# Optimization experiments

Measured on AMD Instinct MI355X. Metric: run time of the kernel, lower is better.

Reference implementation:

```python
"""One inference step of a hybrid decoder trunk (DEPTH layers) with parallel HGRN2 and RG-LRU token-mixer branches merged by per-channel sigmoid gates, followed by a SwiGLU channel mixer, all with sandwich RMSNorm.

Two request groups share the same weights:
  (i)  prompt: x_prompt (BATCH, SEQ, D_MODEL), fresh sequences at positions 0..SEQ-1.
  (ii) sample: x_sample (DEC_BATCH, DEC_SEQ, D_MODEL), positions PAST_LEN..PAST_LEN+DEC_SEQ-1,
       continuing from carried recurrent state:
       state_hgrn (DEPTH, DEC_BATCH, HG_HEADS, HG_DK, HG_DV)  HGRN2 matrix state
       state_lru  (DEPTH, DEC_BATCH, LRU_W)                    RG-LRU hidden vector
       state_conv (DEPTH, DEC_BATCH, CONV_W-1, LRU_W)          last CONV_W-1 pre-conv rows of the RG-LRU branch

returns (y_prompt, y_sample,
         new_hgrn_prompt (DEPTH, BATCH, HG_HEADS, HG_DK, HG_DV),
         new_lru_prompt  (DEPTH, BATCH, LRU_W),
         new_conv_prompt (DEPTH, BATCH, CONV_W-1, LRU_W),
         new_hgrn_sample (DEPTH, DEC_BATCH, HG_HEADS, HG_DK, HG_DV),
         new_lru_sample  (DEPTH, DEC_BATCH, LRU_W),
         new_conv_sample (DEPTH, DEC_BATCH, CONV_W-1, LRU_W))
"""
import jax, jax.numpy as jnp
from jax import lax
import numpy as np

D_MODEL = 1024
BATCH = 8
SEQ = 2048
DEPTH = 1
DEC_BATCH = 128
DEC_SEQ = 1

HG_HEADS = 8
HG_DK = 128
HG_DV = D_MODEL // HG_HEADS
HG_KW = HG_HEADS * HG_DK
HG_VW = HG_HEADS * HG_DV
HG_CHUNK = 16
LRU_W = D_MODEL
LRU_BLOCKS = 8
LRU_BW = LRU_W // LRU_BLOCKS
CONV_W = 4
LRU_C = 8.0
D_FF = ((-(-8 * D_MODEL // 3) + 255) // 256) * 256
EPS = 1e-6
_SIZES = (HG_KW, HG_KW, HG_VW, HG_VW, LRU_W, LRU_W, D_MODEL, D_MODEL)
N_IN = sum(_SIZES)


def _rmsnorm(x, g):
    xf = x.astype(jnp.float32)
    y = xf * lax.rsqrt(jnp.mean(xf * xf, axis=-1, keepdims=True) + EPS) * g.astype(jnp.float32)
    return y.astype(x.dtype)


def _gla_chunk_step(S, xs):
    qc, kc, vc, bc = xs
    C = qc.shape[1]
    causal = jnp.tril(jnp.ones((C, C), bool))[None, :, :, None, None]
    diff = bc[:, :, None] - bc[:, None, :]
    decay = jnp.exp(jnp.where(causal, diff, -jnp.inf))
    scores = jnp.einsum('bthk,bshk,btshk->btsh', qc, kc, decay)
    o = (jnp.einsum('bthk,bhkv->bthv', qc * jnp.exp(bc), S)
         + jnp.einsum('btsh,bshv->bthv', scores, vc))
    b_last = bc[:, -1]
    S_new = (jnp.exp(b_last)[..., None] * S
             + jnp.einsum('bshk,bshv->bhkv', kc * jnp.exp(b_last[:, None] - bc), vc))
    return S_new, o


def _hgrn2(q, k, v, logf, S0, chunk):
    B, T, H, K = q.shape
    V = v.shape[-1]
    n = T // chunk

    def blocks(a):
        return jnp.moveaxis(a.reshape(B, n, chunk, H, a.shape[-1]), 1, 0)

    bc = jnp.cumsum(blocks(logf), axis=2)
    S_last, o = lax.scan(_gla_chunk_step, S0, (blocks(q), blocks(k), blocks(v), bc))
    return jnp.moveaxis(o, 0, 1).reshape(B, T, H, V), S_last


def _causal_conv(x, buf, w, b):
    T = x.shape[1]
    xp = jnp.concatenate([buf.astype(x.dtype), x], axis=1)
    y = b
    for j in range(CONV_W):
        y = y + xp[:, j:j + T] * w[j]
    return y, xp[:, -(CONV_W - 1):]


def _lru_combine(l, r):
    return (l[0] * r[0], r[0] * l[1] + r[1])


def _rglru(xc, ra, ix, log_lambda, h0, fresh):
    log_a = -LRU_C * jax.nn.sigmoid(ra) * jax.nn.softplus(-log_lambda)
    a = jnp.exp(log_a)
    mult = jnp.sqrt(-jnp.expm1(2.0 * log_a))
    if fresh:
        mult = mult.at[:, 0].set(1.0)
    b = mult * (jax.nn.sigmoid(ix) * xc)
    b = b.at[:, 0].add(a[:, 0] * h0)
    _, h = lax.associative_scan(_lru_combine, (a, b), axis=1)
    return h, h[:, -1]


def _layer(x, S0, h0, cbuf, fresh, chunk, lb,
           n_mix_pre, n_mix_post, n_ffn_pre, n_ffn_post, w_in, hg_onorm,
           conv_w, conv_b, wa, ba, wx, bx, log_lambda, w_pa, w_pb, w_o, w_fi, w_fo):
    B, T, _ = x.shape
    f32 = jnp.float32
    xn = _rmsnorm(x, n_mix_pre)
    proj = xn @ w_in
    idx = [int(s) for s in np.cumsum(_SIZES)[:-1]]
    q, fp, iv, og, lx, ly, ga, gb = jnp.split(proj, idx, axis=-1)

    lbh = lb.reshape(HG_HEADS, HG_DK)
    f = lbh + (1.0 - lbh) * jax.nn.sigmoid(fp.astype(f32).reshape(B, T, HG_HEADS, HG_DK))
    logf = jnp.log(f)
    kk = 1.0 - f
    qh = jax.nn.silu(q.astype(f32)).reshape(B, T, HG_HEADS, HG_DK)
    vh = iv.astype(f32).reshape(B, T, HG_HEADS, HG_DV)
    o, S_new = _hgrn2(qh, kk, vh, logf, S0.astype(f32), chunk)
    o = o * lax.rsqrt(jnp.mean(o * o, axis=-1, keepdims=True) + EPS) * hg_onorm.astype(f32)
    o = o * jax.nn.silu(og.astype(f32).reshape(B, T, HG_HEADS, HG_DV))
    out_a = o.reshape(B, T, HG_VW).astype(x.dtype) @ w_pa

    xc, cbuf_new = _causal_conv(lx, cbuf, conv_w, conv_b)
    xb = xc.reshape(B, T, LRU_BLOCKS, LRU_BW)
    ra = (jnp.einsum('btnc,ncd->btnd', xb, wa) + ba).reshape(B, T, LRU_W).astype(f32)
    ix = (jnp.einsum('btnc,ncd->btnd', xb, wx) + bx).reshape(B, T, LRU_W).astype(f32)
    h, h_last = _rglru(xc.astype(f32), ra, ix, log_lambda.astype(f32), h0.astype(f32), fresh)
    out_b = (jax.nn.gelu(ly) * h.astype(x.dtype)) @ w_pb

    merged = jax.nn.sigmoid(ga) * out_a + jax.nn.sigmoid(gb) * out_b
    x = x + _rmsnorm(merged @ w_o, n_mix_post)

    hn = _rmsnorm(x, n_ffn_pre)
    gate, up = jnp.split(hn @ w_fi, 2, axis=-1)
    x = x + _rmsnorm((jax.nn.silu(gate) * up) @ w_fo, n_ffn_post)
    return x, S_new.astype(S0.dtype), h_last.astype(h0.dtype), cbuf_new.astype(cbuf.dtype)


def setup_inputs(seed: int = 0) -> dict:
    key = jax.random.key(seed)
    ks = jax.random.split(key, 32)
    f32 = jnp.float32

    def nrm(k, shape, scale):
        return jax.random.normal(k, shape, f32) * scale

    def gain(k, shape):
        return 1.0 + 0.05 * jax.random.normal(k, shape, f32)

    a_c = jax.random.uniform(ks[20], (DEPTH, LRU_W), f32, 0.9, 0.999)
    s = a_c ** (1.0 / LRU_C)
    log_lambda = jnp.log(s) - jnp.log1p(-s)
    return {
        "x_prompt": nrm(ks[0], (BATCH, SEQ, D_MODEL), 1.0),
        "x_sample": nrm(ks[1], (DEC_BATCH, DEC_SEQ, D_MODEL), 1.0),
        "state_hgrn": nrm(ks[2], (DEPTH, DEC_BATCH, HG_HEADS, HG_DK, HG_DV), 0.3),
        "state_lru": nrm(ks[3], (DEPTH, DEC_BATCH, LRU_W), 0.5),
        "state_conv": nrm(ks[4], (DEPTH, DEC_BATCH, CONV_W - 1, LRU_W), 1.0),
        "norm_mix_pre": gain(ks[5], (DEPTH, D_MODEL)),
        "norm_mix_post": gain(ks[6], (DEPTH, D_MODEL)),
        "norm_ffn_pre": gain(ks[7], (DEPTH, D_MODEL)),
        "norm_ffn_post": gain(ks[8], (DEPTH, D_MODEL)),
        "w_in": nrm(ks[9], (DEPTH, D_MODEL, N_IN), D_MODEL ** -0.5),
        "hg_lb_logits": nrm(ks[10], (DEPTH + 1, HG_KW), 0.5),
        "hg_out_norm": gain(ks[11], (DEPTH, HG_DV)),
        "lru_conv_w": nrm(ks[12], (DEPTH, CONV_W, LRU_W), CONV_W ** -0.5),
        "lru_conv_b": nrm(ks[13], (DEPTH, LRU_W), 0.02),
        "lru_w_a": nrm(ks[14], (DEPTH, LRU_BLOCKS, LRU_BW, LRU_BW), LRU_BW ** -0.5),
        "lru_b_a": nrm(ks[15], (DEPTH, LRU_BLOCKS, LRU_BW), 0.1),
        "lru_w_x": nrm(ks[16], (DEPTH, LRU_BLOCKS, LRU_BW, LRU_BW), LRU_BW ** -0.5),
        "lru_b_x": nrm(ks[17], (DEPTH, LRU_BLOCKS, LRU_BW), 0.1),
        "lru_log_lambda": log_lambda,
        "w_branch_a": nrm(ks[18], (DEPTH, HG_VW, D_MODEL), HG_VW ** -0.5),
        "w_branch_b": nrm(ks[19], (DEPTH, LRU_W, D_MODEL), LRU_W ** -0.5),
        "w_out": nrm(ks[21], (DEPTH, D_MODEL, D_MODEL), D_MODEL ** -0.5),
        "w_ffn_in": nrm(ks[22], (DEPTH, D_MODEL, 2 * D_FF), D_MODEL ** -0.5),
        "w_ffn_out": nrm(ks[23], (DEPTH, D_FF, D_MODEL), D_FF ** -0.5),
    }


def reference(x_prompt, x_sample, state_hgrn, state_lru, state_conv,
              norm_mix_pre, norm_mix_post, norm_ffn_pre, norm_ffn_post, w_in,
              hg_lb_logits, hg_out_norm, lru_conv_w, lru_conv_b, lru_w_a, lru_b_a,
              lru_w_x, lru_b_x, lru_log_lambda, w_branch_a, w_branch_b, w_out,
              w_ffn_in, w_ffn_out):
    lb_all = jnp.cumsum(jax.nn.softmax(hg_lb_logits.astype(jnp.float32), axis=0), axis=0)
    yp, ys = x_prompt, x_sample
    hg_p, lru_p, cv_p, hg_s, lru_s, cv_s = [], [], [], [], [], []
    for l in range(DEPTH):
        lp = (norm_mix_pre[l], norm_mix_post[l], norm_ffn_pre[l], norm_ffn_post[l], w_in[l],
              hg_out_norm[l], lru_conv_w[l], lru_conv_b[l], lru_w_a[l], lru_b_a[l],
              lru_w_x[l], lru_b_x[l], lru_log_lambda[l], w_branch_a[l], w_branch_b[l],
              w_out[l], w_ffn_in[l], w_ffn_out[l])
        S0p = jnp.zeros((BATCH, HG_HEADS, HG_DK, HG_DV), state_hgrn.dtype)
        h0p = jnp.zeros((BATCH, LRU_W), state_lru.dtype)
        c0p = jnp.zeros((BATCH, CONV_W - 1, LRU_W), state_conv.dtype)
        yp, a1, a2, a3 = _layer(yp, S0p, h0p, c0p, True, HG_CHUNK, lb_all[l], *lp)
        ys, b1, b2, b3 = _layer(ys, state_hgrn[l], state_lru[l], state_conv[l], False,
                                ys.shape[1], lb_all[l], *lp)
        hg_p.append(a1); lru_p.append(a2); cv_p.append(a3)
        hg_s.append(b1); lru_s.append(b2); cv_s.append(b3)
    return (yp, ys, jnp.stack(hg_p), jnp.stack(lru_p), jnp.stack(cv_p),
            jnp.stack(hg_s), jnp.stack(lru_s), jnp.stack(cv_s))
```

## Files before the change

### kernel.hip

```cpp
#include <hip/hip_runtime.h>
#include <hip/hip_cooperative_groups.h>
#include <cstdio>
namespace cg = cooperative_groups;

#define LAS __attribute__((address_space(3)))
typedef unsigned short bf16_t;
typedef short bf16x8 __attribute__((ext_vector_type(8)));
typedef short s16x4 __attribute__((ext_vector_type(4)));
typedef float f32x4 __attribute__((ext_vector_type(4)));
typedef float f32x2 __attribute__((ext_vector_type(2)));
typedef unsigned u32x4 __attribute__((ext_vector_type(4)));
typedef unsigned u32x2 __attribute__((ext_vector_type(2)));
#define DI __device__ __forceinline__

constexpr int MP = 16384, MS = 128, MR = MP + MS, MT = 16640;
constexpr int DM = 1024, TSEQ = 2048, NBATCH = 8, DFF = 2816, NFI = 5632;
constexpr float EPS = 1e-6f;
constexpr int NTHREADS = 512;

constexpr size_t O_Y = 0, O_HGP = 16908288, O_LRUP = 17956864, O_CVP = 17965056, O_HGS = 17989632, O_LRUS = 34766848, O_CVS = 34897920;
constexpr size_t SEGB = (size_t)MT * 1024 * 2;
constexpr size_t WS_WIN = 0;
constexpr size_t WS_WPA = WS_WIN + (size_t)8192 * 1024 * 2;
constexpr size_t WS_WPB = WS_WPA + (size_t)1024 * 1024 * 2;
constexpr size_t WS_WO  = WS_WPB + (size_t)1024 * 1024 * 2;
constexpr size_t WS_WFI = WS_WO + (size_t)1024 * 1024 * 2;
constexpr size_t WS_WFO = WS_WFI + (size_t)NFI * 1024 * 2;
constexpr size_t WS_WLA = WS_WFO + (size_t)1024 * DFF * 2;
constexpr size_t WS_WLX = WS_WLA + (size_t)8 * 128 * 128 * 2;
constexpr size_t WS_SEG = WS_WLX + (size_t)8 * 128 * 128 * 2;
constexpr size_t WS_AIN = WS_SEG + 4 * SEGB;
constexpr size_t WS_BIN = WS_AIN + SEGB;
constexpr size_t WS_BAR = WS_BIN + SEGB;
constexpr size_t WS_END = WS_BAR + 16384;
static_assert(WS_END <= (size_t)256 * 1024 * 1024, "workspace");

struct Params { const float* in[24]; float* out; unsigned char* ws; int ph_lo, ph_hi; };

DI unsigned f2bf(float f) { unsigned u = __builtin_bit_cast(unsigned, f); return (u + 0x7fffu + ((u >> 16) & 1u)) >> 16; }
DI unsigned pk2(float lo, float hi) { return f2bf(lo) | (f2bf(hi) << 16); }
DI float bf2f(unsigned short b) { return __builtin_bit_cast(float, ((unsigned)b) << 16); }
DI float bflo(unsigned w) { return __builtin_bit_cast(float, w << 16); }
DI float bfhi(unsigned w) { return __builtin_bit_cast(float, w & 0xffff0000u); }
DI float fexp(float x) { return __expf(x); }
DI float frcp(float x) { return __builtin_amdgcn_rcpf(x); }
DI float sigm(float x) { return frcp(1.0f + fexp(-x)); }
DI float silu(float x) { return x * sigm(x); }
DI float gelu_tanh(float x) { const float u = 1.5957691216f * (x + 0.044715f * x * x * x); return x * sigm(u); }
DI float wave_sum(float v) {
#pragma unroll
    for (int o = 1; o < 64; o <<= 1) v += __shfl_xor(v, o);
    return v;
}
DI u32x4 pack8(const f32x4& a, const f32x4& b) { u32x4 w; w.x = pk2(a[0], a[1]); w.y = pk2(a[2], a[3]); w.z = pk2(b[0], b[1]); w.w = pk2(b[2], b[3]); return w; }
DI void unpack8(const u32x4& w, float (&f)[8]) { f[0] = bflo(w.x); f[1] = bfhi(w.x); f[2] = bflo(w.y); f[3] = bfhi(w.y); f[4] = bflo(w.z); f[5] = bfhi(w.z); f[6] = bflo(w.w); f[7] = bfhi(w.w); }


#define XB_TMO      128
#define XB_XCNT(j)  (256  + 64 * (j))
#define XB_XSUB(j)  (1280 + 64 * (j))
#define XB_XGEN(j)  (2304 + 64 * (j))
#define XB_TOP      3328
#define XB_TOPGEN   3392
#define XCD_BAR_WORDS 3456
#define XB_SPIN_CAP (1u << 18)
DI unsigned xb_ld(unsigned* p)              { return __hip_atomic_load(p, __ATOMIC_RELAXED, __HIP_MEMORY_SCOPE_AGENT); }
DI unsigned xb_add(unsigned* p, unsigned v) { return __hip_atomic_fetch_add(p, v, __ATOMIC_RELAXED, __HIP_MEMORY_SCOPE_AGENT); }
DI unsigned xb_xcc_id() { return (unsigned)__builtin_amdgcn_s_getreg((3 << 11) | 20) & 0xFu; }
#define XB_SPIN(cond, bar) do { unsigned _sp = 0; while (cond) { __builtin_amdgcn_s_sleep(1); \
    if ((++_sp & 255u) == 0u) { if (xb_ld(&(bar)[XB_TMO])) break; if (_sp > XB_SPIN_CAP) { atomicAdd(&(bar)[XB_TMO], 1u); break; } } } } while (0)
struct XcdBarrier { unsigned* bar; unsigned x; volatile LAS unsigned* st; };
DI XcdBarrier xcd_barrier_post(unsigned* bar, volatile LAS unsigned* st) {
    XcdBarrier b; b.bar = bar; b.x = xb_xcc_id(); b.st = st;
    if (threadIdx.x == 0) (void)xb_add(&bar[XB_XCNT(b.x)], 1u);
    return b;
}
DI void xcd_barrier_complete(unsigned* bar, unsigned x, unsigned& nloc, unsigned& nx) {
    const unsigned G = gridDim.x * gridDim.y * gridDim.z;
    unsigned sum, cnt, mine, sp = 0u;
    for (;;) {
        sum = 0u; cnt = 0u; mine = 0u;
#pragma unroll
        for (unsigned j = 0; j < 16; ++j) { const unsigned c = xb_ld(&bar[XB_XCNT(j)]); sum += c; cnt += (c > 0u) ? 1u : 0u; mine = (j == x) ? c : mine; }
        if (sum == G) break;
        __builtin_amdgcn_s_sleep(1);
        if ((++sp & 255u) == 0u) { if (xb_ld(&bar[XB_TMO])) break; if (sp > XB_SPIN_CAP) { atomicAdd(&bar[XB_TMO], 1u); break; } }
    }
    nloc = mine > 0u ? mine : 1u; nx = cnt > 0u ? cnt : 1u;
}
DI void xcd_barrier(const XcdBarrier& b) {
    asm volatile("s_waitcnt vmcnt(0)" ::: "memory");
    __syncthreads();
    if (threadIdx.x == 0) {
        unsigned* bar = b.bar;
        __builtin_amdgcn_s_waitcnt(0);
        unsigned nloc = b.st[0], nx = b.st[1];
        if (nloc == 0u) { xcd_barrier_complete(bar, b.x, nloc, nx); b.st[0] = nloc; b.st[1] = nx; }
        const unsigned old = xb_add(&bar[XB_XSUB(b.x)], 1u);
        const unsigned gen = old / nloc;
        if (old + 1u == (gen + 1u) * nloc) {
            __builtin_amdgcn_fence(__ATOMIC_RELEASE, "agent");
            asm volatile("s_waitcnt vmcnt(0)" ::: "memory");
            const unsigned og = xb_add(&bar[XB_TOP], 1u);
            const unsigned tg = og / nx;
            if (og + 1u == (tg + 1u) * nx) xb_add(&bar[XB_TOPGEN], 1u);
            else XB_SPIN(xb_ld(&bar[XB_TOPGEN]) == tg, bar);
            __builtin_amdgcn_fence(__ATOMIC_ACQUIRE, "agent");
            xb_add(&bar[XB_XGEN(b.x)], 1u);
            asm volatile("s_waitcnt vmcnt(0)" ::: "memory");
        } else {
            XB_SPIN(xb_ld(&bar[XB_XGEN(b.x)]) == gen, bar);
            __builtin_amdgcn_fence(__ATOMIC_ACQUIRE, "agent");
            asm volatile("s_waitcnt vmcnt(0)" ::: "memory");
        }
    }
    __syncthreads();
}

namespace pg8 {
constexpr int BM = 256, BK = 64, HALF = 128, HTB = HALF * BK * 2, STAGE_BYTES = 8 * HTB, NXCD = 8, WGM = 8;
DI int lds_byte(int r, int c) { const int st = (r >> 4) * 2 + (c >> 5), rr = r & 15, cc = c & 31, ob = rr * 64 + cc * 2; return st * 1024 + (ob ^ (((ob >> 9) & 1) << 5)); }
DI void stage_rc(int b, int& R, int& C) { const int st = b / 1024, sb = b % 1024, swz = sb ^ (((sb >> 9) & 1) << 5); R = (st >> 1) * 16 + swz / 64; C = (st & 1) * 32 + (swz % 64) / 2; }
DI int perm32(int rho) { const int n = rho >> 4, i = rho & 15; return 8 * (i >> 2) + 4 * n + (i & 3); }

struct Unit { int pm, pn, part; };
struct Order {
    int nM, nN, nwg, G, c, parts, K;
    const bf16_t *A0, *A1, *B0, *B1;
    DI void init(int nM_, int nN_, int G_, int c_, int K_, const bf16_t* a0, const bf16_t* b0, int parts_ = 1, const bf16_t* a1 = nullptr, const bf16_t* b1 = nullptr) {
        nM = nM_; nN = nN_; nwg = nM * nN; G = G_; c = c_; K = K_; parts = parts_; A0 = a0; B0 = b0; A1 = a1; B1 = b1; }
    DI bool next(int i, Unit& u) const {
        const int ti = (parts == 2) ? (i >> 1) : i; u.part = (parts == 2) ? (i & 1) : 0;
        const long L = (long)ti * G + c; if (L >= nwg) return false;
        int wgid = (int)L; { const int q = nwg / NXCD, r = nwg % NXCD, xcd = wgid % NXCD, off = wgid / NXCD; wgid = (xcd < r ? xcd * (q + 1) : r * (q + 1) + (xcd - r) * q) + off; }
        const int nig = WGM * nN, gid = wgid / nig, fm = gid * WGM, gsz = (nM - fm) < WGM ? (nM - fm) : WGM;
        u.pm = fm + ((wgid % nig) % gsz); u.pn = (wgid % nig) / gsz; return true;
    }
    DI const char* pa(const Unit& u) const { return (const char*)(u.part ? A1 : A0) + (size_t)u.pm * BM * K * 2; }
    DI const char* pb(const Unit& u) const { return (const char*)(u.part ? B1 : B0) + (size_t)u.pn * BM * K * 2; }
};

template <class Epi>
__device__ __forceinline__ void gemm_phase(LAS unsigned char* lds, const Order& S, const Epi& E) {
    const int tid = threadIdx.x, wid = __builtin_amdgcn_readfirstlane(tid >> 6), lane = tid & 63, wr = wid >> 2, wc = wid & 3, fr = lane & 15, fq = lane >> 4;
    const int K = S.K, nt = K / BK;
    unsigned voffA[2], voffB[2];
#pragma unroll
    for (int i = 0; i < 2; ++i) { int R, C; stage_rc(tid * 16 + i * 8192, R, C); const int Rb = (R & ~31) + perm32(R & 31);
        voffA[i] = (unsigned)(R * K + C) * 2u; voffB[i] = (unsigned)(Rb * K + C) * 2u; }
    const size_t kstep = (size_t)(BK * 2);
    const size_t hstep = (size_t)HALF * K * 2;
    const unsigned ldsw = (unsigned)wid * 1024u;
    const int aoff = lds_byte(wr * 64 + fr, fq * 8), boff = lds_byte(wc * 32 + fr, fq * 8);
#define PG8_SA(b, h) (((b) * 2 + (h)) * HTB)
#define PG8_SB(b, h) ((4 + (b) * 2 + (h)) * HTB)
#define PG8_STAGE(bufoff, gbase, voff) do { _Pragma("unroll") for (int _i = 0; _i < 2; ++_i) \
        __builtin_amdgcn_global_load_lds((const unsigned*)((const char*)(gbase) + (voff)[_i]), (LAS unsigned*)(lds + (bufoff) + ldsw + _i * 8192), 16, 0, 0); } while (0)
#define PG8_LDA(dst, b, h) do { _Pragma("unroll") for (int m = 0; m < 4; ++m) _Pragma("unroll") for (int k = 0; k < 2; ++k) dst[m][k] = *(const LAS bf16x8*)(lds + PG8_SA(b, h) + aoff + m * 2048 + k * 1024); } while (0)
#define PG8_LDB(dst, b, h) do { _Pragma("unroll") for (int n = 0; n < 2; ++n) _Pragma("unroll") for (int k = 0; k < 2; ++k) dst[n][k] = *(const LAS bf16x8*)(lds + PG8_SB(b, h) + boff + n * 2048 + k * 1024); } while (0)
#define PG8_MMA(ai, bj, At, Bt) do { __builtin_amdgcn_s_setprio(1); _Pragma("unroll") for (int m = 0; m < 4; ++m) _Pragma("unroll") for (int n = 0; n < 2; ++n) _Pragma("unroll") for (int k = 0; k < 2; ++k) \
        acc[ai][bj][m][n] = __builtin_amdgcn_mfma_f32_16x16x32_bf16(Bt[n][k], At[m][k], acc[ai][bj][m][n], 0, 0, 0); __builtin_amdgcn_s_setprio(0); } while (0)
#define PG8_WAIT_V(n) asm volatile("s_waitcnt vmcnt(" #n ")" ::: "memory")
#define PG8_WAIT_L(n) asm volatile("s_waitcnt lgkmcnt(" #n ")" ::: "memory")
#define PG8_BAR __builtin_amdgcn_s_barrier()
#define PG8_SCHED __builtin_amdgcn_sched_barrier(0)
    Unit cur, nxt; int ui = 0;
    if (!S.next(0, cur)) return;
    f32x4 acc[2][2][4][2];
#pragma unroll
    for (int a = 0; a < 2; ++a)
#pragma unroll
        for (int b = 0; b < 2; ++b)
#pragma unroll
            for (int m = 0; m < 4; ++m)
#pragma unroll
                for (int n = 0; n < 2; ++n) acc[a][b][m][n] = (f32x4){0.f, 0.f, 0.f, 0.f};
    bf16x8 At[4][2], B0[2][2], B1[2][2];
    const char* cA = S.pa(cur); const char* cB = S.pb(cur);
    PG8_STAGE(PG8_SB(0, 0), cB, voffB); PG8_STAGE(PG8_SA(0, 0), cA, voffA); PG8_STAGE(PG8_SB(0, 1), cB + hstep, voffB); PG8_STAGE(PG8_SA(0, 1), cA + hstep, voffA);
    if (wr == 1) PG8_BAR;
    PG8_WAIT_V(4); PG8_BAR;
    PG8_STAGE(PG8_SB(1, 0), cB + kstep, voffB); PG8_STAGE(PG8_SA(1, 0), cA + kstep, voffA); PG8_STAGE(PG8_SB(1, 1), cB + hstep + kstep, voffB);
    PG8_WAIT_V(6); PG8_BAR;
    for (;;) {
        const bool has_next = S.next(ui + 1, nxt);
        const char* nA = has_next ? S.pa(nxt) : cA; const char* nB = has_next ? S.pb(nxt) : cB;
        for (int t = 0; t < nt; t += 2) {
            const bool last = (t == nt - 2);
            const char* a1 = cA + (size_t)(t + 1) * kstep;
            const char* a2 = last ? nA : cA + (size_t)(t + 2) * kstep; const char* b2 = last ? nB : cB + (size_t)(t + 2) * kstep;
            const char* a3 = a2 + kstep; const char* b3 = b2 + kstep;
            PG8_LDB(B0, 0, 0); PG8_SCHED; PG8_LDA(At, 0, 0); PG8_STAGE(PG8_SA(1, 1), a1 + hstep, voffA);
            PG8_WAIT_L(8); PG8_BAR; PG8_WAIT_L(0); PG8_MMA(0, 0, At, B0); PG8_BAR; PG8_SCHED;
            PG8_LDB(B1, 0, 1); PG8_STAGE(PG8_SB(0, 0), b2, voffB);
            PG8_BAR; PG8_WAIT_L(0); PG8_MMA(0, 1, At, B1); PG8_BAR;
            PG8_LDA(At, 0, 1); PG8_STAGE(PG8_SA(0, 0), a2, voffA);
            PG8_BAR; PG8_WAIT_L(0); PG8_MMA(1, 0, At, B0); PG8_BAR; PG8_SCHED;
            PG8_STAGE(PG8_SB(0, 1), b2 + hstep, voffB);
            PG8_WAIT_V(6); PG8_BAR; PG8_MMA(1, 1, At, B1); PG8_BAR;
            PG8_LDB(B0, 1, 0); PG8_SCHED; PG8_LDA(At, 1, 0); PG8_STAGE(PG8_SA(0, 1), a2 + hstep, voffA);
            PG8_WAIT_L(8); PG8_BAR; PG8_WAIT_L(0); PG8_MMA(0, 0, At, B0); PG8_BAR; PG8_SCHED;
            PG8_LDB(B1, 1, 1); PG8_STAGE(PG8_SB(1, 0), b3, voffB);
            PG8_BAR; PG8_WAIT_L(0); PG8_MMA(0, 1, At, B1); PG8_BAR;
            PG8_LDA(At, 1, 1); PG8_STAGE(PG8_SA(1, 0), a3, voffA);
            PG8_BAR; PG8_WAIT_L(0); PG8_MMA(1, 0, At, B0); PG8_BAR; PG8_SCHED;
            PG8_STAGE(PG8_SB(1, 1), b3 + hstep, voffB);
            PG8_WAIT_V(6); PG8_BAR; PG8_MMA(1, 1, At, B1); PG8_BAR;
        }
        E(acc, cur, wr, wc, fr, fq);
        if (!has_next) break;
        if (!E.keep(cur)) {
#pragma unroll
            for (int a = 0; a < 2; ++a)
#pragma unroll
                for (int b = 0; b < 2; ++b)
#pragma unroll
                    for (int m = 0; m < 4; ++m)
#pragma unroll
                        for (int n = 0; n < 2; ++n) acc[a][b][m][n] = (f32x4){0.f, 0.f, 0.f, 0.f};
        }
        cur = nxt; cA = nA; cB = nB; ++ui;
    }
    PG8_WAIT_V(0);
    if (wr == 0) PG8_BAR;
    PG8_BAR;
#undef PG8_SA
#undef PG8_SB
#undef PG8_STAGE
#undef PG8_LDA
#undef PG8_LDB
#undef PG8_MMA
#undef PG8_WAIT_V
#undef PG8_WAIT_L
#undef PG8_BAR
#undef PG8_SCHED
}

typedef f32x4 Acc[2][2][4][2];
struct EpiProjH {
    bf16_t* seg; const float* lbl;
    DI bool keep(const Unit&) const { return false; }
    DI void operator()(Acc& acc, const Unit& u, int wr, int wc, int fr, int fq) const {
        const int colt = u.pn * BM, sg = colt >> 10, cb = (colt & 1023) + wc * 32 + 8 * fq;
        bf16_t* base = seg + (size_t)sg * MT * 1024;
#pragma unroll
        for (int bj = 0; bj < 2; ++bj) {
            const int c0 = cb + bj * HALF;
            float lb[8];
            if (sg == 1) {
#pragma unroll
                for (int j = 0; j < 8; ++j) lb[j] = sigm(lbl[c0 + j] - lbl[1024 + c0 + j]);
            }
#pragma unroll
            for (int ai = 0; ai < 2; ++ai)
#pragma unroll
                for (int m = 0; m < 4; ++m) {
                    const int row = u.pm * BM + wr * 64 + fr + ai * HALF + m * 16;
                    float v[8];
#pragma unroll
                    for (int j = 0; j < 4; ++j) { v[j] = acc[ai][bj][m][0][j]; v[4 + j] = acc[ai][bj][m][1][j]; }
                    if (sg == 0 || sg == 3) {
#pragma unroll
                        for (int j = 0; j < 8; ++j) v[j] = silu(v[j]);
                    } else if (sg == 1) {
#pragma unroll
                        for (int j = 0; j < 8; ++j) v[j] = __logf(lb[j] + (1.0f - lb[j]) * sigm(v[j]));
                    }
                    u32x4 w; w.x = pk2(v[0], v[1]); w.y = pk2(v[2], v[3]); w.z = pk2(v[4], v[5]); w.w = pk2(v[6], v[7]);
                    *(u32x4*)(base + (size_t)row * 1024 + c0) = w;
                }
        }
    }
};
struct EpiProjL {
    bf16_t* seg; float* out;
    DI bool keep(const Unit&) const { return false; }
    DI void operator()(Acc& acc, const Unit& u, int wr, int wc, int fr, int fq) const {
        const int colt = u.pn * BM, sg = colt >> 10, cb = (colt & 1023) + wc * 32 + 8 * fq;
        bf16_t* base = seg + (size_t)sg * MT * 1024;
#pragma unroll
        for (int bj = 0; bj < 2; ++bj) {
            const int c0 = cb + bj * HALF;
#pragma unroll
            for (int ai = 0; ai < 2; ++ai)
#pragma unroll
                for (int m = 0; m < 4; ++m) {
                    const int row = u.pm * BM + wr * 64 + fr + ai * HALF + m * 16;
                    float v[8];
#pragma unroll
                    for (int j = 0; j < 4; ++j) { v[j] = acc[ai][bj][m][0][j]; v[4 + j] = acc[ai][bj][m][1][j]; }
                    if (sg == 0) {
                        float* dst = nullptr;
                        if (row < MP) { const int t = row & (TSEQ - 1); if (t >= TSEQ - 3) dst = out + O_CVP + ((size_t)(row >> 11) * 3 + (t - (TSEQ - 3))) * 1024 + c0; }
                        else if (row < MR) dst = out + O_CVS + ((size_t)(row - MP) * 3 + 2) * 1024 + c0;
                        if (dst) { *(f32x4*)dst = acc[ai][bj][m][0]; *(f32x4*)(dst + 4) = acc[ai][bj][m][1]; }
                    } else if (sg == 1) {
#pragma unroll
                        for (int j = 0; j < 8; ++j) v[j] = gelu_tanh(v[j]);
                    } else {
#pragma unroll
                        for (int j = 0; j < 8; ++j) v[j] = sigm(v[j]);
                    }
                    u32x4 w; w.x = pk2(v[0], v[1]); w.y = pk2(v[2], v[3]); w.z = pk2(v[4], v[5]); w.w = pk2(v[6], v[7]);
                    *(u32x4*)(base + (size_t)row * 1024 + c0) = w;
                }
        }
    }
};
struct EpiMerge {
    const bf16_t *sga, *sgb; bf16_t* dst;
    DI bool keep(const Unit& u) const { return u.part == 0; }
    DI void operator()(Acc& acc, const Unit& u, int wr, int wc, int fr, int fq) const {
#pragma unroll
        for (int bj = 0; bj < 2; ++bj) {
            const int c0 = u.pn * BM + wc * 32 + 8 * fq + bj * HALF;
#pragma unroll
            for (int ai = 0; ai < 2; ++ai)
#pragma unroll
                for (int m = 0; m < 4; ++m) {
                    const int row = u.pm * BM + wr * 64 + fr + ai * HALF + m * 16;
                    const size_t off = (size_t)row * 1024 + c0;
                    float gb[8]; unpack8(*(const u32x4*)(sgb + off), gb);
                    if (u.part == 0) {
                        float ga[8]; unpack8(*(const u32x4*)(sga + off), ga);
#pragma unroll
                        for (int j = 0; j < 4; ++j) { acc[ai][bj][m][0][j] *= ga[j] * frcp(gb[j]); acc[ai][bj][m][1][j] *= ga[4 + j] * frcp(gb[4 + j]); }
                    } else {
                        float v[8];
#pragma unroll
                        for (int j = 0; j < 4; ++j) { v[j] = acc[ai][bj][m][0][j] * gb[j]; v[4 + j] = acc[ai][bj][m][1][j] * gb[4 + j]; }
                        u32x4 w; w.x = pk2(v[0], v[1]); w.y = pk2(v[2], v[3]); w.z = pk2(v[4], v[5]); w.w = pk2(v[6], v[7]);
                        *(u32x4*)(dst + off) = w;
                    }
                }
        }
    }
};
struct EpiF32 {
    float* C;
    DI bool keep(const Unit&) const { return false; }
    DI void operator()(Acc& acc, const Unit& u, int wr, int wc, int fr, int fq) const {
#pragma unroll
        for (int bj = 0; bj < 2; ++bj) {
            const int c0 = u.pn * BM + wc * 32 + 8 * fq + bj * HALF;
#pragma unroll
            for (int ai = 0; ai < 2; ++ai)
#pragma unroll
                for (int m = 0; m < 4; ++m) {
                    const int row = u.pm * BM + wr * 64 + fr + ai * HALF + m * 16;
                    float* p = C + (size_t)row * 1024 + c0;
                    *(f32x4*)p = acc[ai][bj][m][0]; *(f32x4*)(p + 4) = acc[ai][bj][m][1];
                }
        }
    }
};
struct EpiSwiGLU {
    bf16_t* act;
    DI bool keep(const Unit&) const { return false; }
    DI void operator()(Acc& acc, const Unit& u, int wr, int wc, int fr, int fq) const {
        const int c0 = u.pn * HALF + wc * 32 + 8 * fq;
#pragma unroll
        for (int ai = 0; ai < 2; ++ai)
#pragma unroll
            for (int m = 0; m < 4; ++m) {
                const int row = u.pm * BM + wr * 64 + fr + ai * HALF + m * 16;
                float v[8];
#pragma unroll
                for (int j = 0; j < 4; ++j) { v[j] = silu(acc[ai][0][m][0][j]) * acc[ai][1][m][0][j]; v[4 + j] = silu(acc[ai][0][m][1][j]) * acc[ai][1][m][1][j]; }
                u32x4 w; w.x = pk2(v[0], v[1]); w.y = pk2(v[2], v[3]); w.z = pk2(v[4], v[5]); w.w = pk2(v[6], v[7]);
                *(u32x4*)(act + (size_t)row * DFF + c0) = w;
            }
    }
};
}


constexpr int RED_STRIDE = 68, RED_WAVE = 16 * RED_STRIDE, RED_BYTES = 8 * RED_WAVE * 4;
template <int NT>
DI void skinny_core(const bf16_t* A, int lda, const bf16_t* const (&B)[NT], int ldb, int K, LAS float* RED) {
    const int tid = threadIdx.x, lane = tid & 63, w = tid >> 6, fr = lane & 15, fg = lane >> 4;
    f32x4 acc[NT];
#pragma unroll
    for (int nt = 0; nt < NT; ++nt) acc[nt] = (f32x4){0.f, 0.f, 0.f, 0.f};
    const int nper = K >> 8;
    const bf16_t* ap = A + (size_t)fr * lda + 8 * fg + 32 * w;
    const bf16_t* bp[NT];
#pragma unroll
    for (int nt = 0; nt < NT; ++nt) bp[nt] = B[nt] + (size_t)fr * ldb + 8 * fg + 32 * w;
    for (int i0 = 0; i0 < nper; i0 += 4) {
        bf16x8 a[4], b[4][NT];
#pragma unroll
        for (int u = 0; u < 4; ++u) if (i0 + u < nper) {
            a[u] = *(const bf16x8*)(ap + (size_t)(i0 + u) * 256);
#pragma unroll
            for (int nt = 0; nt < NT; ++nt) b[u][nt] = *(const bf16x8*)(bp[nt] + (size_t)(i0 + u) * 256);
        }
#pragma unroll
        for (int u = 0; u < 4; ++u) if (i0 + u < nper) {
#pragma unroll
            for (int nt = 0; nt < NT; ++nt) acc[nt] = __builtin_amdgcn_mfma_f32_16x16x32_bf16(a[u], b[u][nt], acc[nt], 0, 0, 0);
        }
    }
#pragma unroll
    for (int nt = 0; nt < NT; ++nt)
#pragma unroll
        for (int j = 0; j < 4; ++j) RED[w * RED_WAVE + (4 * fg + j) * RED_STRIDE + 16 * nt + fr] = acc[nt][j];
}
DI void skinny_reduce(const LAS float* RED, int row, int col0, float (&v)[8]) {
#pragma unroll
    for (int j = 0; j < 8; ++j) v[j] = 0.f;
#pragma unroll
    for (int w = 0; w < 8; ++w) {
        const f32x4 a = *(const LAS f32x4*)(RED + w * RED_WAVE + row * RED_STRIDE + col0), b = *(const LAS f32x4*)(RED + w * RED_WAVE + row * RED_STRIDE + col0 + 4);
        v[0] += a.x; v[1] += a.y; v[2] += a.z; v[3] += a.w; v[4] += b.x; v[5] += b.y; v[6] += b.z; v[7] += b.w;
    }
}
DI void store8_bf16(bf16_t* dst, const float (&v)[8]) { *(u32x4*)dst = (u32x4){pk2(v[0], v[1]), pk2(v[2], v[3]), pk2(v[4], v[5]), pk2(v[6], v[7])}; }

DI void skinny_proj(const Params& p, LAS unsigned char* lds, int half) {
    LAS float* RED = (LAS float*)lds;
    const bf16_t* XN = (const bf16_t*)p.out + (size_t)MP * 1024;
    const bf16_t* WT = (const bf16_t*)(p.ws + WS_WIN) + (size_t)half * 4096 * 1024;
    bf16_t* SEG = (bf16_t*)(p.ws + WS_SEG);
    const int tid = threadIdx.x;
    for (int u = blockIdx.x; u < 512; u += gridDim.x) {
        const int rt = u & 7, ct = u >> 3;
        const bf16_t* B[4] = {WT + (size_t)(64 * ct) * 1024, WT + (size_t)(64 * ct + 16) * 1024, WT + (size_t)(64 * ct + 32) * 1024, WT + (size_t)(64 * ct + 48) * 1024};
        skinny_core<4>(XN + (size_t)(16 * rt) * 1024, 1024, B, 1024, 1024, RED);
        __syncthreads();
        if (tid < 128) {
            const int r = tid >> 3, c8 = tid & 7, bs = 16 * rt + r, row = MP + bs, col = 64 * ct + 8 * c8, sg = col >> 10, cc = col & 1023;
            float v[8]; skinny_reduce(RED, r, 8 * c8, v);
            if (half == 0) {
                if (sg == 0 || sg == 3) {
#pragma unroll
                    for (int j = 0; j < 8; ++j) v[j] = silu(v[j]);
                } else if (sg == 1) {
#pragma unroll
                    for (int j = 0; j < 8; ++j) { const float lb = sigm(p.in[10][cc + j] - p.in[10][1024 + cc + j]); v[j] = __logf(lb + (1.0f - lb) * sigm(v[j])); }
                }
            } else {
                if (sg == 0) { float* dst = p.out + O_CVS + ((size_t)bs * 3 + 2) * 1024 + cc; *(f32x4*)dst = (f32x4){v[0], v[1], v[2], v[3]}; *(f32x4*)(dst + 4) = (f32x4){v[4], v[5], v[6], v[7]}; }
                else if (sg == 1) {
#pragma unroll
                    for (int j = 0; j < 8; ++j) v[j] = gelu_tanh(v[j]);
                } else {
#pragma unroll
                    for (int j = 0; j < 8; ++j) v[j] = sigm(v[j]);
                }
            }
            store8_bf16(SEG + (size_t)sg * MT * 1024 + (size_t)row * 1024 + cc, v);
        }
        __syncthreads();
    }
}
DI void skinny_merge(const Params& p, LAS unsigned char* lds) {
    LAS float* RED0 = (LAS float*)lds; LAS float* RED1 = (LAS float*)(lds + RED_BYTES);
    bf16_t* SEG = (bf16_t*)(p.ws + WS_SEG);
    const bf16_t* AIN = (const bf16_t*)(p.ws + WS_AIN) + (size_t)MP * 1024; const bf16_t* BIN = (const bf16_t*)(p.ws + WS_BIN) + (size_t)MP * 1024;
    const bf16_t* WA = (const bf16_t*)(p.ws + WS_WPA); const bf16_t* WB = (const bf16_t*)(p.ws + WS_WPB);
    const int tid = threadIdx.x;
    for (int u = blockIdx.x; u < 128; u += gridDim.x) {
        const int rt = u & 7, ct = u >> 3;
        { const bf16_t* B[4] = {WA + (size_t)(64 * ct) * 1024, WA + (size_t)(64 * ct + 16) * 1024, WA + (size_t)(64 * ct + 32) * 1024, WA + (size_t)(64 * ct + 48) * 1024};
          skinny_core<4>(AIN + (size_t)(16 * rt) * 1024, 1024, B, 1024, 1024, RED0); }
        { const bf16_t* B[4] = {WB + (size_t)(64 * ct) * 1024, WB + (size_t)(64 * ct + 16) * 1024, WB + (size_t)(64 * ct + 32) * 1024, WB + (size_t)(64 * ct + 48) * 1024};
          skinny_core<4>(BIN + (size_t)(16 * rt) * 1024, 1024, B, 1024, 1024, RED1); }
        __syncthreads();
        if (tid < 128) {
            const int r = tid >> 3, c8 = tid & 7, row = MP + 16 * rt + r, col = 64 * ct + 8 * c8;
            float va[8], vb[8], ga[8], gb[8]; skinny_reduce(RED0, r, 8 * c8, va); skinny_reduce(RED1, r, 8 * c8, vb);
            const size_t off = (size_t)row * 1024 + col;
            unpack8(*(const u32x4*)(SEG + (size_t)2 * MT * 1024 + off), ga); unpack8(*(const u32x4*)(SEG + (size_t)3 * MT * 1024 + off), gb);
#pragma unroll
            for (int j = 0; j < 8; ++j) va[j] = ga[j] * va[j] + gb[j] * vb[j];
            store8_bf16(SEG + off, va);
        }
        __syncthreads();
    }
}
DI void skinny_f32(LAS unsigned char* lds, const bf16_t* A, int K, const bf16_t* Bt, float* C) {
    LAS float* RED = (LAS float*)lds;
    const int tid = threadIdx.x;
    for (int u = blockIdx.x; u < 128; u += gridDim.x) {
        const int rt = u & 7, ct = u >> 3;
        const bf16_t* B[4] = {Bt + (size_t)(64 * ct) * K, Bt + (size_t)(64 * ct + 16) * K, Bt + (size_t)(64 * ct + 32) * K, Bt + (size_t)(64 * ct + 48) * K};
        skinny_core<4>(A + (size_t)(MP + 16 * rt) * K, K, B, K, K, RED);
        __syncthreads();
        if (tid < 128) {
            const int r = tid >> 3, c8 = tid & 7, row = MP + 16 * rt + r, col = 64 * ct + 8 * c8;
            float v[8]; skinny_reduce(RED, r, 8 * c8, v);
            float* dst = C + (size_t)row * 1024 + col; *(f32x4*)dst = (f32x4){v[0], v[1], v[2], v[3]}; *(f32x4*)(dst + 4) = (f32x4){v[4], v[5], v[6], v[7]};
        }
        __syncthreads();
    }
}
DI void skinny_swiglu(const Params& p, LAS unsigned char* lds) {
    LAS float* RED = (LAS float*)lds;
    bf16_t* SEG = (bf16_t*)(p.ws + WS_SEG);
    const bf16_t* HN = SEG + (size_t)MP * 1024; const bf16_t* WT = (const bf16_t*)(p.ws + WS_WFI); bf16_t* ACT = SEG + (size_t)MT * 1024;
    const int tid = threadIdx.x;
    int u0, ustep;
    if (gridDim.x == 256) { u0 = (int)blockIdx.x - 128; ustep = 128; } else { u0 = blockIdx.x; ustep = gridDim.x; }
    if (u0 < 0) return;
    for (int u = u0; u < 704; u += ustep) {
        const int rt = u & 7, cg = u >> 3, pn = cg >> 2, j0 = 32 * (cg & 3);
        const bf16_t* B[4] = {WT + (size_t)(256 * pn + j0) * 1024, WT + (size_t)(256 * pn + j0 + 16) * 1024, WT + (size_t)(256 * pn + 128 + j0) * 1024, WT + (size_t)(256 * pn + 128 + j0 + 16) * 1024};
        skinny_core<4>(HN + (size_t)(16 * rt) * 1024, 1024, B, 1024, 1024, RED);
        __syncthreads();
        if (tid < 64) {
            const int r = tid >> 2, c8 = tid & 3, row = MP + 16 * rt + r;
            float g[8], up[8]; skinny_reduce(RED, r, 8 * c8, g); skinny_reduce(RED, r, 32 + 8 * c8, up);
#pragma unroll
            for (int j = 0; j < 8; ++j) g[j] = silu(g[j]) * up[j];
            store8_bf16(ACT + (size_t)row * DFF + 128 * pn + j0 + 8 * c8, g);
        }
        __syncthreads();
    }
}

DI void p0_transpose_item(const float* W, int N, int k0, int src_n0, bf16_t* WT, int Kdst, int dst_r0, LAS float* scr, int lane) {
#pragma unroll 8
    for (int i = 0; i < 32; ++i) { const int kk = 2 * i + (lane >> 5); scr[kk * 33 + (lane & 31)] = W[(size_t)(k0 + kk) * N + src_n0 + (lane & 31)]; }
    asm volatile("s_waitcnt lgkmcnt(0)" ::: "memory");
    const int c = lane & 7;
#pragma unroll
    for (int j = 0; j < 4; ++j) { const int n = (lane >> 3) + 8 * j; const LAS float* s = scr + (8 * c) * 33 + n;
        u32x4 o; o.x = pk2(s[0 * 33], s[1 * 33]); o.y = pk2(s[2 * 33], s[3 * 33]); o.z = pk2(s[4 * 33], s[5 * 33]); o.w = pk2(s[6 * 33], s[7 * 33]);
        *(u32x4*)(WT + (size_t)(dst_r0 + n) * Kdst + k0 + 8 * c) = o; }
    asm volatile("s_waitcnt lgkmcnt(0)" ::: "memory");
}
DI const float* xrow_ptr(const Params& p, int row) { return row < MP ? p.in[0] + (size_t)row * DM : p.in[1] + (size_t)(row - MP) * DM; }

DI void phase_prep(const Params& p, LAS unsigned char* lds) {
    const int tid = threadIdx.x, lane = tid & 63, wave = tid >> 6;
    const int gw = blockIdx.x * 8 + wave, NGW = gridDim.x * 8;
    LAS float* scr = (LAS float*)(lds + wave * 16384);
    unsigned char* ws = p.ws;
    constexpr int I_IN = 16 * 256, I_SQ = 16 * 32, I_FI = 16 * 176, I_FO = 44 * 32, I_L = 8 * 8;
    constexpr int NITEMS = I_IN + 3 * I_SQ + I_FI + I_FO + 2 * I_L;
    for (int it = gw; it < NITEMS; it += NGW) {
        int r = it;
        if (r < I_IN) { const int kb = r / 256, nb = r % 256; p0_transpose_item(p.in[9], 8192, 64 * kb, 32 * nb, (bf16_t*)(ws + WS_WIN), 1024, 32 * nb, scr, lane); continue; } r -= I_IN;
        if (r < 3 * I_SQ) { const int w = r / I_SQ, q = r % I_SQ, kb = q / 32, nb = q % 32;
            p0_transpose_item(p.in[w == 0 ? 19 : (w == 1 ? 20 : 21)], 1024, 64 * kb, 32 * nb, (bf16_t*)(ws + (w == 0 ? WS_WPA : (w == 1 ? WS_WPB : WS_WO))), 1024, 32 * nb, scr, lane); continue; } r -= 3 * I_SQ;
        if (r < I_FI) { const int kb = r / 176, nb = r % 176, d0 = 32 * nb, pn = d0 >> 8, h = (d0 >> 7) & 1, j = d0 & 127;
            p0_transpose_item(p.in[22], NFI, 64 * kb, h * DFF + pn * 128 + j, (bf16_t*)(ws + WS_WFI), 1024, d0, scr, lane); continue; } r -= I_FI;
        if (r < I_FO) { const int kb = r / 32, nb = r % 32; p0_transpose_item(p.in[23], 1024, 64 * kb, 32 * nb, (bf16_t*)(ws + WS_WFO), DFF, 32 * nb, scr, lane); continue; } r -= I_FO;
        { const int w = r / I_L, q = r % I_L, blk = q / 8, kb = (q % 8) / 4, nb = q % 4;
          p0_transpose_item(p.in[w == 0 ? 14 : 16] + (size_t)blk * 16384, 128, 64 * kb, 32 * nb, (bf16_t*)(ws + (w == 0 ? WS_WLA : WS_WLX)) + (size_t)blk * 16384, 128, 32 * nb, scr, lane); }
    }
    bf16_t* XN = (bf16_t*)p.out;
    const float* g = p.in[5];
    for (int m = gw; m < MT; m += NGW) {
        u32x2* o = (u32x2*)(XN + (size_t)m * DM) + lane;
        if (m >= MR) {
#pragma unroll
            for (int j = 0; j < 4; ++j) o[64 * j] = (u32x2){0u, 0u};
            continue; }
        const f32x4* xr = (const f32x4*)xrow_ptr(p, m) + lane;
        f32x4 v[4]; float s = 0.f;
#pragma unroll
        for (int j = 0; j < 4; ++j) { v[j] = xr[64 * j]; s += (v[j].x * v[j].x + v[j].y * v[j].y) + (v[j].z * v[j].z + v[j].w * v[j].w); }
        const float rstd = rsqrtf(wave_sum(s) * (1.f / DM) + EPS);
#pragma unroll
        for (int j = 0; j < 4; ++j) { const f32x4 gg = ((const f32x4*)g)[lane + 64 * j];
            o[64 * j] = (u32x2){pk2(v[j].x * rstd * gg.x, v[j].y * rstd * gg.y), pk2(v[j].z * rstd * gg.z, v[j].w * rstd * gg.w)}; }
    }
    for (int i = blockIdx.x * NTHREADS + tid; i < MS * 2 * 1024; i += gridDim.x * NTHREADS) {
        const int b = i / 2048, r = (i / 1024) & 1, c = i & 1023;
        p.out[O_CVS + ((size_t)b * 3 + r) * 1024 + c] = p.in[4][((size_t)b * 3 + r + 1) * 1024 + c];
    }
}

DI void phase_r1(const Params& p, const float* MO, bf16_t* HN) {
    const int tid = threadIdx.x, lane = tid & 63, wave = tid >> 6;
    const int gw = blockIdx.x * 8 + wave, NGW = gridDim.x * 8;
    const float* g1 = p.in[6]; const float* g2 = p.in[7];
    for (int m = gw; m < MR; m += NGW) {
        const f32x4* xr = (const f32x4*)xrow_ptr(p, m) + lane;
        const f32x4* mr = (const f32x4*)(MO + (size_t)m * DM) + lane;
        f32x4 x[4], o[4]; float s = 0.f;
#pragma unroll
        for (int j = 0; j < 4; ++j) { x[j] = xr[64 * j]; o[j] = mr[64 * j]; s += (o[j].x * o[j].x + o[j].y * o[j].y) + (o[j].z * o[j].z + o[j].w * o[j].w); }
        const float r1 = rsqrtf(wave_sum(s) * (1.f / DM) + EPS);
        float s2 = 0.f;
#pragma unroll
        for (int j = 0; j < 4; ++j) { const f32x4 gg = ((const f32x4*)g1)[lane + 64 * j]; x[j] = x[j] + o[j] * r1 * gg; s2 += (x[j].x * x[j].x + x[j].y * x[j].y) + (x[j].z * x[j].z + x[j].w * x[j].w); }
        const float r2 = rsqrtf(wave_sum(s2) * (1.f / DM) + EPS);
        f32x4* yo = (f32x4*)(p.out + O_Y + (size_t)m * DM) + lane;
        u32x2* ho = (u32x2*)(HN + (size_t)m * DM) + lane;
#pragma unroll
        for (int j = 0; j < 4; ++j) { yo[64 * j] = x[j]; const f32x4 gg = ((const f32x4*)g2)[lane + 64 * j];
            ho[64 * j] = (u32x2){pk2(x[j].x * r2 * gg.x, x[j].y * r2 * gg.y), pk2(x[j].z * r2 * gg.z, x[j].w * r2 * gg.w)}; }
    }
}
DI void phase_r2(const Params& p, const float* FO) {
    const int tid = threadIdx.x, lane = tid & 63, wave = tid >> 6;
    const int gw = blockIdx.x * 8 + wave, NGW = gridDim.x * 8;
    const float* g = p.in[8];
    for (int m = gw; m < MR; m += NGW) {
        f32x4* yr = (f32x4*)(p.out + O_Y + (size_t)m * DM) + lane;
        const f32x4* fr = (const f32x4*)(FO + (size_t)m * DM) + lane;
        f32x4 x[4], o[4]; float s = 0.f;
#pragma unroll
        for (int j = 0; j < 4; ++j) { x[j] = yr[64 * j]; o[j] = fr[64 * j]; s += (o[j].x * o[j].x + o[j].y * o[j].y) + (o[j].z * o[j].z + o[j].w * o[j].w); }
        const float r1 = rsqrtf(wave_sum(s) * (1.f / DM) + EPS);
#pragma unroll
        for (int j = 0; j < 4; ++j) { const f32x4 gg = ((const f32x4*)g)[lane + 64 * j]; yr[64 * j] = x[j] + o[j] * r1 * gg; }
    }
}

constexpr int HG_GRAW = 0, HG_BC = 16384, HG_TOT = 49152, HG_QT = 51200, HG_KT = 68608, HG_KTT = 86016, HG_VT = 104448, HG_PB = 122880, HG_OB = 0, HG_END = 132096;
constexpr int QS = 136, TS = 72, OS = 132;

DI void hgrn_prompt_item(const Params& p, LAS unsigned char* lds, int b, int h) {
    const int tid = threadIdx.x, lane = tid & 63, w = tid >> 6, fr = lane & 15, fg = lane >> 4;
    const bf16_t* SQ = (const bf16_t*)(p.ws + WS_SEG);
    const bf16_t* SG = SQ + (size_t)MT * 1024; const bf16_t* SV = SG + (size_t)MT * 1024; const bf16_t* SO = SV + (size_t)MT * 1024;
    bf16_t* AIN = (bf16_t*)(p.ws + WS_AIN);
    LAS bf16_t* Graw = (LAS bf16_t*)(lds + HG_GRAW); LAS float* BC = (LAS float*)(lds + HG_BC); LAS float* TOT = (LAS float*)(lds + HG_TOT);
    LAS bf16_t* QT = (LAS bf16_t*)(lds + HG_QT); LAS bf16_t* KT = (LAS bf16_t*)(lds + HG_KT); LAS bf16_t* KTT = (LAS bf16_t*)(lds + HG_KTT);
    LAS bf16_t* VT = (LAS bf16_t*)(lds + HG_VT); LAS bf16_t* PB = (LAS bf16_t*)(lds + HG_PB); LAS float* OB = (LAS float*)(lds + HG_OB);
    const int as = tid >> 3, akg = tid & 7;
    const int bk = tid & 127, bj = tid >> 7;
    f32x4 Sacc[8];
#pragma unroll
    for (int i = 0; i < 8; ++i) Sacc[i] = (f32x4){0.f, 0.f, 0.f, 0.f};
    const size_t rowbase = (size_t)b * TSEQ;
    const int colh = h * 128;
    u32x4 rq[2], rg[2], rv[2];
    { const size_t off = (rowbase + as) * 1024 + colh + 16 * akg;
      rq[0] = *(const u32x4*)(SQ + off); rq[1] = *(const u32x4*)(SQ + off + 8); rg[0] = *(const u32x4*)(SG + off); rg[1] = *(const u32x4*)(SG + off + 8);
      rv[0] = *(const u32x4*)(SV + off); rv[1] = *(const u32x4*)(SV + off + 8); }
    const float on_lo = 0.f; (void)on_lo;
    for (int c = 0; c < TSEQ / 64; ++c) {
        *(LAS u32x4*)(Graw + as * 128 + 16 * akg) = rg[0]; *(LAS u32x4*)(Graw + as * 128 + 16 * akg + 8) = rg[1];
        { const unsigned vw[8] = {rv[0].x, rv[0].y, rv[0].z, rv[0].w, rv[1].x, rv[1].y, rv[1].z, rv[1].w};
#pragma unroll
          for (int i = 0; i < 8; ++i) { VT[(16 * akg + 2 * i) * TS + as] = (bf16_t)(vw[i] & 0xffffu); VT[(16 * akg + 2 * i + 1) * TS + as] = (bf16_t)(vw[i] >> 16); } }
        float qf[16], gf[16];
        unpack8(rq[0], *(float(*)[8])&qf[0]); unpack8(rq[1], *(float(*)[8])&qf[8]);
        unpack8(rg[0], *(float(*)[8])&gf[0]); unpack8(rg[1], *(float(*)[8])&gf[8]);
        if (c + 1 < TSEQ / 64) { const size_t off = (rowbase + (size_t)(c + 1) * 64 + as) * 1024 + colh + 16 * akg;
            rq[0] = *(const u32x4*)(SQ + off); rq[1] = *(const u32x4*)(SQ + off + 8); rg[0] = *(const u32x4*)(SG + off); rg[1] = *(const u32x4*)(SG + off + 8);
            rv[0] = *(const u32x4*)(SV + off); rv[1] = *(const u32x4*)(SV + off + 8); }
        __syncthreads();
        float gl[16], lc[16];
        { float run = 0.f;
#pragma unroll
          for (int i = 0; i < 16; ++i) { gl[i] = bf2f(Graw[(16 * bj + i) * 128 + bk]); run += gl[i]; lc[i] = run; }
          TOT[bj * 128 + bk] = run; }
        __syncthreads();
        float base = 0.f, total = 0.f;
#pragma unroll
        for (int j = 0; j < 4; ++j) { const float t = TOT[j * 128 + bk]; base += (j < bj) ? t : 0.f; total += t; }
        {
            unsigned kw[8];
#pragma unroll
            for (int i = 0; i < 16; i += 2) {
                const float b0 = base + lc[i], b1 = base + lc[i + 1];
                BC[(16 * bj + i) * 128 + bk] = b0; BC[(16 * bj + i + 1) * 128 + bk] = b1;
                const float k0 = (1.0f - fexp(gl[i])) * fexp(total - b0), k1 = (1.0f - fexp(gl[i + 1])) * fexp(total - b1);
                kw[i >> 1] = pk2(k0, k1);
            }
            *(LAS u32x4*)(KTT + bk * TS + 16 * bj) = (u32x4){kw[0], kw[1], kw[2], kw[3]};
            *(LAS u32x4*)(KTT + bk * TS + 16 * bj + 8) = (u32x4){kw[4], kw[5], kw[6], kw[7]};
        }
        __syncthreads();
        {
            float bc[16];
#pragma unroll
            for (int i = 0; i < 4; ++i) { const f32x4 t = *(const LAS f32x4*)(BC + as * 128 + 16 * akg + 4 * i); bc[4 * i] = t.x; bc[4 * i + 1] = t.y; bc[4 * i + 2] = t.z; bc[4 * i + 3] = t.w; }
            unsigned qw[8], kw[8];
#pragma unroll
            for (int i = 0; i < 16; i += 2) {
                const float e0 = fexp(bc[i]), e1 = fexp(bc[i + 1]);
                const float n0 = fexp(fminf(-bc[i], 80.f)), n1 = fexp(fminf(-bc[i + 1], 80.f));
                qw[i >> 1] = pk2(qf[i] * e0, qf[i + 1] * e1);
                kw[i >> 1] = pk2((1.0f - fexp(gf[i])) * n0, (1.0f - fexp(gf[i + 1])) * n1);
            }
            *(LAS u32x4*)(QT + as * QS + 16 * akg) = (u32x4){qw[0], qw[1], qw[2], qw[3]}; *(LAS u32x4*)(QT + as * QS + 16 * akg + 8) = (u32x4){qw[4], qw[5], qw[6], qw[7]};
            *(LAS u32x4*)(KT + as * QS + 16 * akg) = (u32x4){kw[0], kw[1], kw[2], kw[3]}; *(LAS u32x4*)(KT + as * QS + 16 * akg + 8) = (u32x4){kw[4], kw[5], kw[6], kw[7]};
        }
        __syncthreads();
#pragma unroll
        for (int q2 = 0; q2 < 2; ++q2) {
            const int id = 2 * w + q2, ti = id >> 2, si = id & 3;
            f32x4 pacc = (f32x4){0.f, 0.f, 0.f, 0.f};
            if (si <= ti) {
#pragma unroll
                for (int ks = 0; ks < 4; ++ks) {
                    const bf16x8 a = *(const LAS bf16x8*)(KT + (16 * si + fr) * QS + 32 * ks + 8 * fg);
                    const bf16x8 bq = *(const LAS bf16x8*)(QT + (16 * ti + fr) * QS + 32 * ks + 8 * fg);
                    pacc = __builtin_amdgcn_mfma_f32_16x16x32_bf16(a, bq, pacc, 0, 0, 0);
                }
            }
            const int t = 16 * ti + fr, s0 = 16 * si + 4 * fg;
            float pv[4];
#pragma unroll
            for (int j = 0; j < 4; ++j) pv[j] = (s0 + j <= t) ? pacc[j] : 0.f;
            *(LAS u32x2*)(PB + t * TS + s0) = (u32x2){pk2(pv[0], pv[1]), pk2(pv[2], pv[3])};
        }
        f32x4 oacc[4];
#pragma unroll
        for (int ti = 0; ti < 4; ++ti) oacc[ti] = (f32x4){0.f, 0.f, 0.f, 0.f};
#pragma unroll
        for (int pp = 0; pp < 4; ++pp) {
            const u32x4 sb = pack8(Sacc[2 * pp], Sacc[2 * pp + 1]);
            const bf16x8 bfrag = __builtin_bit_cast(bf16x8, sb);
#pragma unroll
            for (int ti = 0; ti < 4; ++ti) {
                const u32x2 lo = *(const LAS u32x2*)(QT + (16 * ti + fr) * QS + 32 * pp + 4 * fg);
                const u32x2 hi = *(const LAS u32x2*)(QT + (16 * ti + fr) * QS + 32 * pp + 16 + 4 * fg);
                const bf16x8 a = __builtin_bit_cast(bf16x8, (u32x4){lo.x, lo.y, hi.x, hi.y});
                oacc[ti] = __builtin_amdgcn_mfma_f32_16x16x32_bf16(a, bfrag, oacc[ti], 0, 0, 0);
            }
        }
        {
            const float dk = 0.f; (void)dk;
            bf16x8 vb[2];
#pragma unroll
            for (int ks = 0; ks < 2; ++ks) vb[ks] = *(const LAS bf16x8*)(VT + (16 * w + fr) * TS + 32 * ks + 8 * fg);
#pragma unroll
            for (int kt = 0; kt < 8; ++kt) {
                float dsc[4];
#pragma unroll
                for (int j = 0; j < 4; ++j) { const int k = 16 * kt + 4 * fg + j; dsc[j] = fexp(TOT[k] + TOT[128 + k] + TOT[256 + k] + TOT[384 + k]); }
                f32x4 sa = Sacc[kt];
#pragma unroll
                for (int j = 0; j < 4; ++j) sa[j] *= dsc[j];
#pragma unroll
                for (int ks = 0; ks < 2; ++ks) {
                    const bf16x8 a = *(const LAS bf16x8*)(KTT + (16 * kt + fr) * TS + 32 * ks + 8 * fg);
                    sa = __builtin_amdgcn_mfma_f32_16x16x32_bf16(a, vb[ks], sa, 0, 0, 0);
                }
                Sacc[kt] = sa;
            }
            __syncthreads();
#pragma unroll
            for (int ti = 0; ti < 4; ++ti) {
#pragma unroll
                for (int ks = 0; ks < 2; ++ks) {
                    if (ks * 32 <= ti * 16 + 15) {
                        const bf16x8 a = *(const LAS bf16x8*)(PB + (16 * ti + fr) * TS + 32 * ks + 8 * fg);
                        oacc[ti] = __builtin_amdgcn_mfma_f32_16x16x32_bf16(a, vb[ks], oacc[ti], 0, 0, 0);
                    }
                }
            }
        }
#pragma unroll
        for (int ti = 0; ti < 4; ++ti)
#pragma unroll
            for (int j = 0; j < 4; ++j) OB[(16 * ti + 4 * fg + j) * OS + 16 * w + fr] = oacc[ti][j];
        __syncthreads();
        {
            float o[16]; float ss = 0.f;
#pragma unroll
            for (int i = 0; i < 4; ++i) { const f32x4 t = *(const LAS f32x4*)(OB + as * OS + 16 * akg + 4 * i); o[4 * i] = t.x; o[4 * i + 1] = t.y; o[4 * i + 2] = t.z; o[4 * i + 3] = t.w; ss += (t.x * t.x + t.y * t.y) + (t.z * t.z + t.w * t.w); }
            ss += __shfl_xor(ss, 1); ss += __shfl_xor(ss, 2); ss += __shfl_xor(ss, 4);
            const float rstd = rsqrtf(ss * (1.f / 128.f) + EPS);
            const size_t off = (rowbase + (size_t)c * 64 + as) * 1024 + colh + 16 * akg;
            float gt[16]; unpack8(*(const u32x4*)(SO + off), *(float(*)[8])&gt[0]); unpack8(*(const u32x4*)(SO + off + 8), *(float(*)[8])&gt[8]);
            const float* onw = p.in[11] + 16 * akg;
            unsigned ow[8];
#pragma unroll
            for (int i = 0; i < 16; i += 2) ow[i >> 1] = pk2(o[i] * rstd * onw[i] * gt[i], o[i + 1] * rstd * onw[i + 1] * gt[i + 1]);
            *(u32x4*)(AIN + off) = (u32x4){ow[0], ow[1], ow[2], ow[3]}; *(u32x4*)(AIN + off + 8) = (u32x4){ow[4], ow[5], ow[6], ow[7]};
        }
        __syncthreads();
    }
    float* so = p.out + O_HGP + ((size_t)b * 8 + h) * 16384;
#pragma unroll
    for (int kt = 0; kt < 8; ++kt)
#pragma unroll
        for (int j = 0; j < 4; ++j) so[(16 * kt + 4 * fg + j) * 128 + 16 * w + fr] = Sacc[kt][j];
}

DI void hgrn_sample_item(const Params& p, LAS unsigned char* lds, int bs, int h) {
    const int tid = threadIdx.x;
    const bf16_t* SQ = (const bf16_t*)(p.ws + WS_SEG);
    const bf16_t* SG = SQ + (size_t)MT * 1024; const bf16_t* SV = SG + (size_t)MT * 1024; const bf16_t* SO = SV + (size_t)MT * 1024;
    bf16_t* AIN = (bf16_t*)(p.ws + WS_AIN);
    LAS float* RED = (LAS float*)lds;
    LAS float* RSS = (LAS float*)(lds + 8192);
    const size_t roff = (size_t)(MP + bs) * 1024 + h * 128;
    const int v4 = (tid & 31) * 4, kq = tid >> 5;
    const float* S0 = p.in[2] + ((size_t)bs * 8 + h) * 16384;
    float* S1 = p.out + O_HGS + ((size_t)bs * 8 + h) * 16384;
    const u32x2 vw = *(const u32x2*)(SV + roff + v4);
    const f32x4 vv = (f32x4){bflo(vw.x), bfhi(vw.x), bflo(vw.y), bfhi(vw.y)};
    f32x4 op = (f32x4){0.f, 0.f, 0.f, 0.f};
#pragma unroll
    for (int i = 0; i < 8; ++i) {
        const int k = 8 * kq + i;
        const float f = fexp(bf2f(SG[roff + k])), kk = 1.0f - f, q = bf2f(SQ[roff + k]);
        const f32x4 s0 = *(const f32x4*)(S0 + (size_t)k * 128 + v4);
        const f32x4 sn = s0 * f + vv * kk;
        *(f32x4*)(S1 + (size_t)k * 128 + v4) = sn;
        op += sn * q;
    }
    *(LAS f32x4*)(RED + kq * 128 + v4) = op;
    __syncthreads();
    float o = 0.f;
    if (tid < 128) {
#pragma unroll
        for (int j = 0; j < 16; ++j) o += RED[j * 128 + tid];
        const float ss = wave_sum(o * o);
        if ((tid & 63) == 0) RSS[tid >> 6] = ss;
    }
    __syncthreads();
    if (tid < 128) {
        const float rstd = rsqrtf((RSS[0] + RSS[1]) * (1.f / 128.f) + EPS);
        const float r = o * rstd * p.in[11][tid] * bf2f(SO[roff + tid]);
        AIN[roff + tid] = (bf16_t)f2bf(r);
    }
    __syncthreads();
}

DI void phase_hgrn(const Params& p, LAS unsigned char* lds) {
    const int NI = 64 + MS * 8;
    for (int it = blockIdx.x; it < NI; it += gridDim.x) {
        if (it < 64) hgrn_prompt_item(p, lds, it >> 3, it & 7);
        else { const int r = it - 64; hgrn_sample_item(p, lds, r >> 3, r & 7); }
    }
}

constexpr int LR_XC = 0, LR_RA = 69632, LR_IX = 103424, LR_COMP = 137216, LR_END = 141312;
constexpr int XS = 136, RS = 33;
DI float neg_expm1(float x) {
    if (x > -0.1f) { return -x * (1.0f + x * (0.5f + x * (0.16666667f + x * 0.041666668f))); }
    return 1.0f - fexp(x);
}
DI void lru_item(const Params& p, LAS unsigned char* lds, bool sample, int b, int n, int dq) {
    const int tid0 = threadIdx.x, fr0 = tid0 & 15;
    const bf16_t* SLX = (const bf16_t*)(p.ws + WS_SEG); const bf16_t* SLY = SLX + (size_t)MT * 1024;
    bf16_t* BIN = (bf16_t*)(p.ws + WS_BIN);
    LAS bf16_t* XC = (LAS bf16_t*)(lds + LR_XC); LAS float* RA = (LAS float*)(lds + LR_RA); LAS float* IX = (LAS float*)(lds + LR_IX); LAS f32x2* COMP = (LAS f32x2*)(lds + LR_COMP);
    const int ch0 = n * 128;
    const float bias_a0 = p.in[15][ch0 + 32 * dq + fr0], bias_a1 = p.in[15][ch0 + 32 * dq + 16 + fr0];
    const float bias_x0 = p.in[17][ch0 + 32 * dq + fr0], bias_x1 = p.in[17][ch0 + 32 * dq + 16 + fr0];
    const float lam = p.in[18][ch0 + 32 * dq + (tid0 & 31)];
    const float sp8 = 8.0f * (lam > 15.f ? fexp(-lam) : log1pf(fexp(-lam)));
    float hcar = 0.f;
    const int ntiles = sample ? 1 : (TSEQ / 256);
    for (int tile = 0; tile < ntiles; ++tile) {
        const int t0 = tile * 256;
        int tid = threadIdx.x; asm volatile("" : "+v"(tid));
        const int lane = tid & 63, w = tid >> 6, fr = lane & 15, fg = lane >> 4;
        const int c8 = tid & 15, tr = tid >> 4;
        const int sd = tid & 31, sub = tid >> 5, sch = ch0 + 32 * dq + sd;
        {
        float cw[4][8], cbv[8];
#pragma unroll
        for (int j = 0; j < 4; ++j) { const f32x4 w0 = *(const f32x4*)(p.in[12] + j * 1024 + ch0 + 8 * c8), w1 = *(const f32x4*)(p.in[12] + j * 1024 + ch0 + 8 * c8 + 4);
            cw[j][0] = w0.x; cw[j][1] = w0.y; cw[j][2] = w0.z; cw[j][3] = w0.w; cw[j][4] = w1.x; cw[j][5] = w1.y; cw[j][6] = w1.z; cw[j][7] = w1.w; }
        { const f32x4 w0 = *(const f32x4*)(p.in[13] + ch0 + 8 * c8), w1 = *(const f32x4*)(p.in[13] + ch0 + 8 * c8 + 4);
            cbv[0] = w0.x; cbv[1] = w0.y; cbv[2] = w0.z; cbv[3] = w0.w; cbv[4] = w1.x; cbv[5] = w1.y; cbv[6] = w1.z; cbv[7] = w1.w; }
        if (!sample) {
#pragma unroll 1
            for (int hh2 = 0; hh2 < 2; ++hh2) {
                float xin[7][8];
#pragma unroll
                for (int r = 0; r < 7; ++r) {
                    const int t = t0 + 8 * tr + 4 * hh2 - 3 + r;
                    if (t >= 0) unpack8(*(const u32x4*)(SLX + ((size_t)b * TSEQ + t) * 1024 + ch0 + 8 * c8), xin[r]);
                    else {
#pragma unroll
                        for (int i = 0; i < 8; ++i) xin[r][i] = 0.f; }
                }
#pragma unroll
                for (int r = 0; r < 4; ++r) {
                    float y[8];
#pragma unroll
                    for (int i = 0; i < 8; ++i) y[i] = cbv[i] + xin[r][i] * cw[0][i] + xin[r + 1][i] * cw[1][i] + xin[r + 2][i] * cw[2][i] + xin[r + 3][i] * cw[3][i];
                    *(LAS u32x4*)(XC + (8 * tr + 4 * hh2 + r) * XS + 8 * c8) = (u32x4){pk2(y[0], y[1]), pk2(y[2], y[3]), pk2(y[4], y[5]), pk2(y[6], y[7])};
                }
            }
        } else {
#pragma unroll
            for (int r = 0; r < 4; ++r) {
                const int bs = 4 * tr + r;
                float y[8], lx[8];
                unpack8(*(const u32x4*)(SLX + (size_t)(MP + bs) * 1024 + ch0 + 8 * c8), lx);
                const float* cs = p.in[4] + (size_t)bs * 3 * 1024 + ch0 + 8 * c8;
#pragma unroll
                for (int i = 0; i < 8; ++i) y[i] = cbv[i] + cs[i] * cw[0][i] + cs[1024 + i] * cw[1][i] + cs[2048 + i] * cw[2][i] + lx[i] * cw[3][i];
                *(LAS u32x4*)(XC + bs * XS + 8 * c8) = (u32x4){pk2(y[0], y[1]), pk2(y[2], y[3]), pk2(y[4], y[5]), pk2(y[6], y[7])};
            }
        }
        }
        __syncthreads();
        {
        bf16x8 wb[2][2][4];
        {
            const bf16_t* WA = (const bf16_t*)(p.ws + WS_WLA) + (size_t)n * 16384; const bf16_t* WX = (const bf16_t*)(p.ws + WS_WLX) + (size_t)n * 16384;
#pragma unroll
            for (int nt = 0; nt < 2; ++nt)
#pragma unroll
                for (int ks = 0; ks < 4; ++ks) {
                    const int off = (32 * dq + 16 * nt + fr) * 128 + 32 * ks + 8 * fg;
                    wb[0][nt][ks] = *(const bf16x8*)(WA + off); wb[1][nt][ks] = *(const bf16x8*)(WX + off);
                }
        }
#pragma unroll
        for (int tt2 = 0; tt2 < 2; ++tt2) {
            const int tt = 2 * w + tt2;
            if (sample && tt >= 8) break;
            f32x4 acc[2][2];
#pragma unroll
            for (int m = 0; m < 2; ++m)
#pragma unroll
                for (int nt = 0; nt < 2; ++nt) acc[m][nt] = (f32x4){0.f, 0.f, 0.f, 0.f};
#pragma unroll
            for (int ks = 0; ks < 4; ++ks) {
                const bf16x8 a = *(const LAS bf16x8*)(XC + (16 * tt + fr) * XS + 32 * ks + 8 * fg);
#pragma unroll
                for (int m = 0; m < 2; ++m)
#pragma unroll
                    for (int nt = 0; nt < 2; ++nt) acc[m][nt] = __builtin_amdgcn_mfma_f32_16x16x32_bf16(a, wb[m][nt][ks], acc[m][nt], 0, 0, 0);
            }
#pragma unroll
            for (int nt = 0; nt < 2; ++nt)
#pragma unroll
                for (int j = 0; j < 4; ++j) {
                    RA[(16 * tt + 4 * fg + j) * RS + 16 * nt + fr] = acc[0][nt][j] + (nt ? bias_a1 : bias_a0);
                    IX[(16 * tt + 4 * fg + j) * RS + 16 * nt + fr] = acc[1][nt][j] + (nt ? bias_x1 : bias_x0);
                }
        }
        }
        __syncthreads();
        if (!sample) {
            float av[16], bv[16]; float Ap = 1.f, Hl = 0.f;
#pragma unroll
            for (int i = 0; i < 16; ++i) {
                const int tl = 16 * sub + i;
                const float ra = RA[tl * RS + sd], ix = IX[tl * RS + sd], xc = bf2f(XC[tl * XS + 32 * dq + sd]);
                const float la = -sp8 * sigm(ra);
                const float a = fexp(la);
                float mult = sqrtf(neg_expm1(2.0f * la));
                if (t0 + tl == 0) mult = 1.0f;
                const float bb = mult * sigm(ix) * xc;
                av[i] = a; bv[i] = bb; Hl = a * Hl + bb; Ap *= a;
            }
            COMP[sub * 32 + sd] = (f32x2){Ap, Hl};
            __syncthreads();
            float hin = hcar, hall = hcar;
#pragma unroll
            for (int s2 = 0; s2 < 16; ++s2) { const f32x2 cpp = COMP[s2 * 32 + sd]; hall = cpp.x * hall + cpp.y; if (s2 < sub) hin = hall; }
            hcar = hall;
            float hh = hin;
#pragma unroll
            for (int i = 0; i < 16; ++i) {
                hh = av[i] * hh + bv[i];
                const size_t off = ((size_t)b * TSEQ + t0 + 16 * sub + i) * 1024 + sch;
                BIN[off] = (bf16_t)f2bf(bf2f(SLY[off]) * hh);
            }
            if (tile == ntiles - 1 && sub == 15) p.out[O_LRUP + (size_t)b * 1024 + sch] = hh;
        } else {
#pragma unroll
            for (int i = 0; i < 8; ++i) {
                const int bs = 8 * sub + i;
                const float ra = RA[bs * RS + sd], ix = IX[bs * RS + sd], xc = bf2f(XC[bs * XS + 32 * dq + sd]);
                const float la = -sp8 * sigm(ra);
                const float a = fexp(la), mult = sqrtf(neg_expm1(2.0f * la));
                const float hh = a * p.in[3][(size_t)bs * 1024 + sch] + mult * sigm(ix) * xc;
                const size_t off = (size_t)(MP + bs) * 1024 + sch;
                BIN[off] = (bf16_t)f2bf(bf2f(SLY[off]) * hh);
                p.out[O_LRUS + (size_t)bs * 1024 + sch] = hh;
            }
        }
        __syncthreads();
    }
}
DI void phase_lru(const Params& p, LAS unsigned char* lds) {
    const int NI = 256 + 32;
    for (int it = blockIdx.x; it < NI; it += gridDim.x) {
        if (it < 256) lru_item(p, lds, false, it >> 5, (it >> 2) & 7, it & 3);
        else { const int r = it - 256; lru_item(p, lds, true, 0, r >> 2, r & 3); }
    }
}

constexpr int LDS_BYTES = 144 * 1024;
static_assert(HG_END <= LDS_BYTES - 16 && LR_END <= LDS_BYTES - 16 && pg8::STAGE_BYTES <= LDS_BYTES - 16 && 2 * RED_BYTES <= LDS_BYTES - 16, "lds");

__global__ void __launch_bounds__(NTHREADS) fwd_kernel(Params p) {
    extern __shared__ __attribute__((aligned(16))) unsigned char lds_raw[];
    LAS unsigned char* lds = (LAS unsigned char*)lds_raw;
    cg::grid_group grid = cg::this_grid();
    if (p.ph_hi < 0) grid.sync();
    volatile LAS unsigned* bst = (volatile LAS unsigned*)(lds + LDS_BYTES - 16);
    if (threadIdx.x < 4) bst[threadIdx.x] = 0u;
    __syncthreads();
    const XcdBarrier xbar = xcd_barrier_post((unsigned*)(p.ws + WS_BAR), bst);
    const int lo = p.ph_lo, hi = p.ph_hi;
    unsigned char* ws = p.ws;
    bf16_t* SEG = (bf16_t*)(ws + WS_SEG);
    bf16_t* XN = (bf16_t*)p.out;
    const int G = gridDim.x, c = blockIdx.x;
    constexpr int NM = MP / 256;
#ifndef PHMASK
#define PHMASK 0x7ff
#endif
#define IN(k) (((PHMASK >> (k)) & 1) && lo <= (k) && (k) < hi)
#define SYNC(k) do { if (IN(k) && IN((k) + 1)) xcd_barrier(xbar); } while (0)
#ifndef DUPMASK
#define DUPMASK 0
#endif
#define DUP(k) (((DUPMASK >> (k)) & 1) ? 2 : 1)
#define RUN(k, ...) do { if (IN(k)) for (int rep = 0; rep < DUP(k); ++rep) { if (rep) xcd_barrier(xbar); __VA_ARGS__ } } while (0)
    RUN(0, phase_prep(p, lds););
    SYNC(0);
    RUN(1, { pg8::Order S; S.init(NM, 16, G, c, 1024, XN, (const bf16_t*)(ws + WS_WIN));
        pg8::EpiProjH E{SEG, p.in[10]}; pg8::gemm_phase(lds, S, E); skinny_proj(p, lds, 0); });
    SYNC(1);
    RUN(2, phase_hgrn(p, lds););
    SYNC(2);
    RUN(3, { pg8::Order S; S.init(NM, 16, G, c, 1024, XN, (const bf16_t*)(ws + WS_WIN) + (size_t)4096 * 1024);
        pg8::EpiProjL E{SEG, p.out}; pg8::gemm_phase(lds, S, E); skinny_proj(p, lds, 1); });
    SYNC(3);
    RUN(4, phase_lru(p, lds););
    SYNC(4);
    RUN(5, { pg8::Order S; S.init(NM, 4, G, c, 1024, (const bf16_t*)(ws + WS_AIN), (const bf16_t*)(ws + WS_WPA), 2, (const bf16_t*)(ws + WS_BIN), (const bf16_t*)(ws + WS_WPB));
        pg8::EpiMerge E{SEG + (size_t)2 * MT * 1024, SEG + (size_t)3 * MT * 1024, SEG}; pg8::gemm_phase(lds, S, E); skinny_merge(p, lds); });
    SYNC(5);
    RUN(6, { pg8::Order S; S.init(NM, 4, G, c, 1024, SEG, (const bf16_t*)(ws + WS_WO));
        pg8::EpiF32 E{(float*)(SEG + (size_t)2 * MT * 1024)}; pg8::gemm_phase(lds, S, E); skinny_f32(lds, SEG, 1024, (const bf16_t*)(ws + WS_WO), (float*)(SEG + (size_t)2 * MT * 1024)); });
    SYNC(6);
    RUN(7, phase_r1(p, (const float*)(SEG + (size_t)2 * MT * 1024), SEG););
    SYNC(7);
    RUN(8, { pg8::Order S; S.init(NM, 22, G, c, 1024, SEG, (const bf16_t*)(ws + WS_WFI));
        pg8::EpiSwiGLU E{SEG + (size_t)MT * 1024}; pg8::gemm_phase(lds, S, E); skinny_swiglu(p, lds); });
    SYNC(8);
    RUN(9, { pg8::Order S; S.init(NM, 4, G, c, DFF, SEG + (size_t)MT * 1024, (const bf16_t*)(ws + WS_WFO));
        pg8::EpiF32 E{(float*)(ws + WS_AIN)}; pg8::gemm_phase(lds, S, E); skinny_f32(lds, SEG + (size_t)MT * 1024, DFF, (const bf16_t*)(ws + WS_WFO), (float*)(ws + WS_AIN)); });
    SYNC(9);
    RUN(10, phase_r2(p, (const float*)(ws + WS_AIN)););
#ifdef EXTRA_SYNCS
    for (int i = 0; i < EXTRA_SYNCS; ++i) xcd_barrier(xbar);
#endif
#undef RUN
#undef IN
#undef SYNC
}

constexpr int NPHASES = 11;
#ifndef MK_PER_PHASE
#define MK_PER_PHASE 0
#endif

extern "C" void kernel_launch(void* const* d_in, const int* in_sizes, int n_in, void* d_out, int out_size, void* d_ws, size_t ws_size, hipStream_t stream) {
    static int grid = 0;
    if (grid == 0) {
        int dev = 0, cus = 0, per_cu = 0;
        hipGetDevice(&dev);
        hipDeviceGetAttribute(&cus, hipDeviceAttributeMultiprocessorCount, dev);
        hipFuncSetAttribute((const void*)fwd_kernel, hipFuncAttributeMaxDynamicSharedMemorySize, LDS_BYTES);
        hipOccupancyMaxActiveBlocksPerMultiprocessor(&per_cu, (const void*)fwd_kernel, NTHREADS, LDS_BYTES);
        if (per_cu < 1) per_cu = 1;
        grid = cus * per_cu;
        if (ws_size < WS_END) fprintf(stderr, "kernel_launch: workspace too small: %zu < %zu\n", ws_size, (size_t)WS_END);
        fprintf(stderr, "kernel_launch: cus %d per_cu %d grid %d ws %zu\n", cus, per_cu, grid, ws_size);
    }
    Params p{};
    for (int i = 0; i < 24; ++i) p.in[i] = (const float*)d_in[i];
    p.out = (float*)d_out; p.ws = (unsigned char*)d_ws;
#if MK_PER_PHASE
    for (int ph = 0; ph < NPHASES; ++ph) {
        p.ph_lo = ph; p.ph_hi = ph + 1;
        hipLaunchKernelGGL(fwd_kernel, dim3(grid), dim3(NTHREADS), LDS_BYTES, stream, p);
    }
#else
    p.ph_lo = 0; p.ph_hi = NPHASES;
    (void)hipMemsetAsync((unsigned char*)d_ws + WS_BAR, 0, 16384, stream);
    void* args[] = {&p};
    hipError_t e = hipLaunchCooperativeKernel((const void*)fwd_kernel, dim3(grid), dim3(NTHREADS), args, LDS_BYTES, stream);
    if (e != hipSuccess) fprintf(stderr, "cooperative launch failed: %s (grid %d)\n", hipGetErrorString(e), grid);
#endif
}
```

Measured before the change: 1.305 ms.

## Split HGRN2 prompt scan into segmented two-pass scan across more blocks

The prompt HGRN2 recurrence is split into four sequence segments per (batch, head). A first pass computes per-segment state contributions and log-decay totals into workspace, and a second pass combines the prefix states and computes outputs. This raises parallelism from 64 work items to 256, at the cost of an extra grid barrier, redundant gate and key work in pass two, and extra global traffic for the segment states. The gates are also switched to base-2 logs and exponents (hardware exp2), and bf16 packing now uses the native convert instruction.

```diff
diff --git a/kernel.hip b/kernel.hip
--- a/kernel.hip
+++ b/kernel.hip
@@ -32,13 +32,17 @@
 constexpr size_t WS_AIN = WS_SEG + 4 * SEGB;
 constexpr size_t WS_BIN = WS_AIN + SEGB;
 constexpr size_t WS_BAR = WS_BIN + SEGB;
-constexpr size_t WS_END = WS_BAR + 16384;
+constexpr size_t WS_HC = WS_BAR + 16384;
+constexpr size_t WS_HL = WS_HC + (size_t)64 * 3 * 16384 * 4;
+constexpr size_t WS_END = WS_HL + (size_t)64 * 3 * 128 * 4;
 static_assert(WS_END <= (size_t)256 * 1024 * 1024, "workspace");
 
 struct Params { const float* in[24]; float* out; unsigned char* ws; int ph_lo, ph_hi; };
 
-DI unsigned f2bf(float f) { unsigned u = __builtin_bit_cast(unsigned, f); return (u + 0x7fffu + ((u >> 16) & 1u)) >> 16; }
-DI unsigned pk2(float lo, float hi) { return f2bf(lo) | (f2bf(hi) << 16); }
+typedef __bf16 hbf16x2 __attribute__((ext_vector_type(2)));
+DI unsigned pk2(float lo, float hi) { const f32x2 v = {lo, hi}; return __builtin_bit_cast(unsigned, __builtin_convertvector(v, hbf16x2)); }
+DI unsigned f2bf(float f) { return pk2(f, 0.f) & 0xffffu; }
+DI float fexp2(float x) { return __builtin_amdgcn_exp2f(x); }
 DI float bf2f(unsigned short b) { return __builtin_bit_cast(float, ((unsigned)b) << 16); }
 DI float bflo(unsigned w) { return __builtin_bit_cast(float, w << 16); }
 DI float bfhi(unsigned w) { return __builtin_bit_cast(float, w & 0xffff0000u); }
@@ -264,7 +268,7 @@
                         for (int j = 0; j < 8; ++j) v[j] = silu(v[j]);
                     } else if (sg == 1) {
 #pragma unroll
-                        for (int j = 0; j < 8; ++j) v[j] = __logf(lb[j] + (1.0f - lb[j]) * sigm(v[j]));
+                        for (int j = 0; j < 8; ++j) v[j] = __log2f(lb[j] + (1.0f - lb[j]) * sigm(v[j]));
                     }
                     u32x4 w; w.x = pk2(v[0], v[1]); w.y = pk2(v[2], v[3]); w.z = pk2(v[4], v[5]); w.w = pk2(v[6], v[7]);
                     *(u32x4*)(base + (size_t)row * 1024 + c0) = w;
@@ -437,7 +441,7 @@
                     for (int j = 0; j < 8; ++j) v[j] = silu(v[j]);
                 } else if (sg == 1) {
 #pragma unroll
-                    for (int j = 0; j < 8; ++j) { const float lb = sigm(p.in[10][cc + j] - p.in[10][1024 + cc + j]); v[j] = __logf(lb + (1.0f - lb) * sigm(v[j])); }
+                    for (int j = 0; j < 8; ++j) { const float lb = sigm(p.in[10][cc + j] - p.in[10][1024 + cc + j]); v[j] = __log2f(lb + (1.0f - lb) * sigm(v[j])); }
                 }
             } else {
                 if (sg == 0) { float* dst = p.out + O_CVS + ((size_t)bs * 3 + 2) * 1024 + cc; *(f32x4*)dst = (f32x4){v[0], v[1], v[2], v[3]}; *(f32x4*)(dst + 4) = (f32x4){v[4], v[5], v[6], v[7]}; }
@@ -611,132 +615,167 @@
     }
 }
 
-constexpr int HG_GRAW = 0, HG_BC = 16384, HG_TOT = 49152, HG_QT = 51200, HG_KT = 68608, HG_KTT = 86016, HG_VT = 104448, HG_PB = 122880, HG_OB = 0, HG_END = 132096;
+constexpr int HG_GRAW = 0, HG_BC = 16384, HG_TOT = 49152, HG_DK = 51200, HG_QT = 51712, HG_KT = 69120, HG_KTT = 86528, HG_VT = 104960, HG_PB = 123392, HG_OB = HG_QT, HG_END = 132608;
 constexpr int QS = 136, TS = 72, OS = 132;
-
-DI void hgrn_prompt_item(const Params& p, LAS unsigned char* lds, int b, int h) {
-    const int tid = threadIdx.x, lane = tid & 63, w = tid >> 6, fr = lane & 15, fg = lane >> 4;
+constexpr int NSEG = 4, TSEG = TSEQ / NSEG, NCH = TSEG / 64;
+static_assert(HG_OB + 64 * OS * 4 <= HG_KTT, "OB must fit over QT/KT");
+
+template <int PASS>
+DI void hgrn_seg_item(const Params& p, LAS unsigned char* lds, int b, int h, int seg) {
+    const int tid0 = threadIdx.x, lane0 = tid0 & 63, w0 = tid0 >> 6, fr0 = lane0 & 15, fg0 = lane0 >> 4;
     const bf16_t* SQ = (const bf16_t*)(p.ws + WS_SEG);
     const bf16_t* SG = SQ + (size_t)MT * 1024; const bf16_t* SV = SG + (size_t)MT * 1024; const bf16_t* SO = SV + (size_t)MT * 1024;
     bf16_t* AIN = (bf16_t*)(p.ws + WS_AIN);
-    LAS bf16_t* Graw = (LAS bf16_t*)(lds + HG_GRAW); LAS float* BC = (LAS float*)(lds + HG_BC); LAS float* TOT = (LAS float*)(lds + HG_TOT);
+    float* HC = (float*)(p.ws + WS_HC); float* HL = (float*)(p.ws + WS_HL);
+    LAS bf16_t* Graw = (LAS bf16_t*)(lds + HG_GRAW); LAS float* BC = (LAS float*)(lds + HG_BC); LAS float* TOT = (LAS float*)(lds + HG_TOT); LAS float* DK = (LAS float*)(lds + HG_DK);
     LAS bf16_t* QT = (LAS bf16_t*)(lds + HG_QT); LAS bf16_t* KT = (LAS bf16_t*)(lds + HG_KT); LAS bf16_t* KTT = (LAS bf16_t*)(lds + HG_KTT);
     LAS bf16_t* VT = (LAS bf16_t*)(lds + HG_VT); LAS bf16_t* PB = (LAS bf16_t*)(lds + HG_PB); LAS float* OB = (LAS float*)(lds + HG_OB);
-    const int as = tid >> 3, akg = tid & 7;
-    const int bk = tid & 127, bj = tid >> 7;
+    const int bh = b * 8 + h;
     f32x4 Sacc[8];
 #pragma unroll
     for (int i = 0; i < 8; ++i) Sacc[i] = (f32x4){0.f, 0.f, 0.f, 0.f};
-    const size_t rowbase = (size_t)b * TSEQ;
+    if (PASS == 2) {
+        for (int j = 0; j < seg; ++j) {
+            const float* hc = HC + ((size_t)bh * 3 + j) * 16384; const float* hl = HL + ((size_t)bh * 3 + j) * 128;
+#pragma unroll
+            for (int kt = 0; kt < 8; ++kt)
+#pragma unroll
+                for (int jj = 0; jj < 4; ++jj) { const int k = 16 * kt + 4 * fg0 + jj; Sacc[kt][jj] = fexp2(hl[k]) * Sacc[kt][jj] + hc[k * 128 + 16 * w0 + fr0]; }
+        }
+    }
+    const size_t rowbase = (size_t)b * TSEQ + (size_t)seg * TSEG;
     const int colh = h * 128;
+    float lsum = 0.f;
     u32x4 rq[2], rg[2], rv[2];
-    { const size_t off = (rowbase + as) * 1024 + colh + 16 * akg;
-      rq[0] = *(const u32x4*)(SQ + off); rq[1] = *(const u32x4*)(SQ + off + 8); rg[0] = *(const u32x4*)(SG + off); rg[1] = *(const u32x4*)(SG + off + 8);
-      rv[0] = *(const u32x4*)(SV + off); rv[1] = *(const u32x4*)(SV + off + 8); }
-    const float on_lo = 0.f; (void)on_lo;
-    for (int c = 0; c < TSEQ / 64; ++c) {
+    {
+        const int as = tid0 >> 3, akg = tid0 & 7, lane = lane0, w = w0;
+        const size_t off = (rowbase + as) * 1024 + colh + 16 * akg;
+        rg[0] = *(const u32x4*)(SG + off); rg[1] = *(const u32x4*)(SG + off + 8);
+        if (PASS == 2) { rq[0] = *(const u32x4*)(SQ + off); rq[1] = *(const u32x4*)(SQ + off + 8); }
+        const size_t offv = (rowbase + lane) * 1024 + colh + 16 * w;
+        rv[0] = *(const u32x4*)(SV + offv); rv[1] = *(const u32x4*)(SV + offv + 8);
+    }
+    for (int c = 0; c < NCH; ++c) {
+        int tid = threadIdx.x; asm volatile("" : "+v"(tid));
+        const int lane = tid & 63, w = tid >> 6, fr = lane & 15, fg = lane >> 4;
+        const int as = tid >> 3, akg = tid & 7;
+        const int bk = tid & 127, bj = tid >> 7;
         *(LAS u32x4*)(Graw + as * 128 + 16 * akg) = rg[0]; *(LAS u32x4*)(Graw + as * 128 + 16 * akg + 8) = rg[1];
         { const unsigned vw[8] = {rv[0].x, rv[0].y, rv[0].z, rv[0].w, rv[1].x, rv[1].y, rv[1].z, rv[1].w};
 #pragma unroll
-          for (int i = 0; i < 8; ++i) { VT[(16 * akg + 2 * i) * TS + as] = (bf16_t)(vw[i] & 0xffffu); VT[(16 * akg + 2 * i + 1) * TS + as] = (bf16_t)(vw[i] >> 16); } }
-        float qf[16], gf[16];
-        unpack8(rq[0], *(float(*)[8])&qf[0]); unpack8(rq[1], *(float(*)[8])&qf[8]);
-        unpack8(rg[0], *(float(*)[8])&gf[0]); unpack8(rg[1], *(float(*)[8])&gf[8]);
-        if (c + 1 < TSEQ / 64) { const size_t off = (rowbase + (size_t)(c + 1) * 64 + as) * 1024 + colh + 16 * akg;
-            rq[0] = *(const u32x4*)(SQ + off); rq[1] = *(const u32x4*)(SQ + off + 8); rg[0] = *(const u32x4*)(SG + off); rg[1] = *(const u32x4*)(SG + off + 8);
-            rv[0] = *(const u32x4*)(SV + off); rv[1] = *(const u32x4*)(SV + off + 8); }
-        __syncthreads();
-        float gl[16], lc[16];
+          for (int i = 0; i < 8; ++i) { VT[(16 * w + 2 * i) * TS + lane] = (bf16_t)(vw[i] & 0xffffu); VT[(16 * w + 2 * i + 1) * TS + lane] = (bf16_t)(vw[i] >> 16); } }
+        u32x4 cq[2], go[2];
+        if (PASS == 2) { cq[0] = rq[0]; cq[1] = rq[1];
+            const size_t offo = (rowbase + (size_t)c * 64 + as) * 1024 + colh + 16 * akg; go[0] = *(const u32x4*)(SO + offo); go[1] = *(const u32x4*)(SO + offo + 8); }
+        if (c + 1 < NCH) {
+            const size_t off = (rowbase + (size_t)(c + 1) * 64 + as) * 1024 + colh + 16 * akg;
+            rg[0] = *(const u32x4*)(SG + off); rg[1] = *(const u32x4*)(SG + off + 8);
+            if (PASS == 2) { rq[0] = *(const u32x4*)(SQ + off); rq[1] = *(const u32x4*)(SQ + off + 8); }
+            const size_t offv = (rowbase + (size_t)(c + 1) * 64 + lane) * 1024 + colh + 16 * w;
+            rv[0] = *(const u32x4*)(SV + offv); rv[1] = *(const u32x4*)(SV + offv + 8);
+        }
+        __syncthreads();
+        float gl[16];
         { float run = 0.f;
 #pragma unroll
-          for (int i = 0; i < 16; ++i) { gl[i] = bf2f(Graw[(16 * bj + i) * 128 + bk]); run += gl[i]; lc[i] = run; }
+          for (int i = 0; i < 16; ++i) { gl[i] = bf2f(Graw[(16 * bj + i) * 128 + bk]); run += gl[i]; }
           TOT[bj * 128 + bk] = run; }
         __syncthreads();
-        float base = 0.f, total = 0.f;
-#pragma unroll
-        for (int j = 0; j < 4; ++j) { const float t = TOT[j * 128 + bk]; base += (j < bj) ? t : 0.f; total += t; }
         {
+            float base = 0.f, total = 0.f;
+#pragma unroll
+            for (int j = 0; j < 4; ++j) { const float t = TOT[j * 128 + bk]; base += (j < bj) ? t : 0.f; total += t; }
+            if (bj == 0) { DK[bk] = fexp2(total); lsum += total; }
             unsigned kw[8];
-#pragma unroll
-            for (int i = 0; i < 16; i += 2) {
-                const float b0 = base + lc[i], b1 = base + lc[i + 1];
-                BC[(16 * bj + i) * 128 + bk] = b0; BC[(16 * bj + i + 1) * 128 + bk] = b1;
-                const float k0 = (1.0f - fexp(gl[i])) * fexp(total - b0), k1 = (1.0f - fexp(gl[i + 1])) * fexp(total - b1);
-                kw[i >> 1] = pk2(k0, k1);
+            float run = base;
+#pragma unroll
+            for (int i = 0; i < 16; ++i) {
+                run += gl[i];
+                if (PASS == 2) BC[(16 * bj + i) * 128 + bk] = run;
+                gl[i] = fexp2(gl[i]);
+            }
+            float d = fexp2(total - run);
+#pragma unroll
+            for (int i = 15; i >= 1; i -= 2) {
+                const float kk1 = 1.0f - gl[i], kk0 = 1.0f - gl[i - 1];
+                const float d1 = d, d0 = d * gl[i]; d = d0 * gl[i - 1];
+                kw[i >> 1] = pk2(kk0 * d0, kk1 * d1);
+                if (PASS == 2) { Graw[(16 * bj + i) * 128 + bk] = (bf16_t)f2bf(kk1); Graw[(16 * bj + i - 1) * 128 + bk] = (bf16_t)f2bf(kk0); }
             }
             *(LAS u32x4*)(KTT + bk * TS + 16 * bj) = (u32x4){kw[0], kw[1], kw[2], kw[3]};
             *(LAS u32x4*)(KTT + bk * TS + 16 * bj + 8) = (u32x4){kw[4], kw[5], kw[6], kw[7]};
         }
         __syncthreads();
-        {
-            float bc[16];
-#pragma unroll
-            for (int i = 0; i < 4; ++i) { const f32x4 t = *(const LAS f32x4*)(BC + as * 128 + 16 * akg + 4 * i); bc[4 * i] = t.x; bc[4 * i + 1] = t.y; bc[4 * i + 2] = t.z; bc[4 * i + 3] = t.w; }
-            unsigned qw[8], kw[8];
-#pragma unroll
-            for (int i = 0; i < 16; i += 2) {
-                const float e0 = fexp(bc[i]), e1 = fexp(bc[i + 1]);
-                const float n0 = fexp(fminf(-bc[i], 80.f)), n1 = fexp(fminf(-bc[i + 1], 80.f));
-                qw[i >> 1] = pk2(qf[i] * e0, qf[i + 1] * e1);
-                kw[i >> 1] = pk2((1.0f - fexp(gf[i])) * n0, (1.0f - fexp(gf[i + 1])) * n1);
-            }
-            *(LAS u32x4*)(QT + as * QS + 16 * akg) = (u32x4){qw[0], qw[1], qw[2], qw[3]}; *(LAS u32x4*)(QT + as * QS + 16 * akg + 8) = (u32x4){qw[4], qw[5], qw[6], qw[7]};
-            *(LAS u32x4*)(KT + as * QS + 16 * akg) = (u32x4){kw[0], kw[1], kw[2], kw[3]}; *(LAS u32x4*)(KT + as * QS + 16 * akg + 8) = (u32x4){kw[4], kw[5], kw[6], kw[7]};
-        }
-        __syncthreads();
-#pragma unroll
-        for (int q2 = 0; q2 < 2; ++q2) {
-            const int id = 2 * w + q2, ti = id >> 2, si = id & 3;
-            f32x4 pacc = (f32x4){0.f, 0.f, 0.f, 0.f};
-            if (si <= ti) {
-#pragma unroll
-                for (int ks = 0; ks < 4; ++ks) {
-                    const bf16x8 a = *(const LAS bf16x8*)(KT + (16 * si + fr) * QS + 32 * ks + 8 * fg);
-                    const bf16x8 bq = *(const LAS bf16x8*)(QT + (16 * ti + fr) * QS + 32 * ks + 8 * fg);
-                    pacc = __builtin_amdgcn_mfma_f32_16x16x32_bf16(a, bq, pacc, 0, 0, 0);
-                }
-            }
-            const int t = 16 * ti + fr, s0 = 16 * si + 4 * fg;
-            float pv[4];
-#pragma unroll
-            for (int j = 0; j < 4; ++j) pv[j] = (s0 + j <= t) ? pacc[j] : 0.f;
-            *(LAS u32x2*)(PB + t * TS + s0) = (u32x2){pk2(pv[0], pv[1]), pk2(pv[2], pv[3])};
-        }
         f32x4 oacc[4];
-#pragma unroll
-        for (int ti = 0; ti < 4; ++ti) oacc[ti] = (f32x4){0.f, 0.f, 0.f, 0.f};
-#pragma unroll
-        for (int pp = 0; pp < 4; ++pp) {
-            const u32x4 sb = pack8(Sacc[2 * pp], Sacc[2 * pp + 1]);
-            const bf16x8 bfrag = __builtin_bit_cast(bf16x8, sb);
-#pragma unroll
-            for (int ti = 0; ti < 4; ++ti) {
-                const u32x2 lo = *(const LAS u32x2*)(QT + (16 * ti + fr) * QS + 32 * pp + 4 * fg);
-                const u32x2 hi = *(const LAS u32x2*)(QT + (16 * ti + fr) * QS + 32 * pp + 16 + 4 * fg);
-                const bf16x8 a = __builtin_bit_cast(bf16x8, (u32x4){lo.x, lo.y, hi.x, hi.y});
-                oacc[ti] = __builtin_amdgcn_mfma_f32_16x16x32_bf16(a, bfrag, oacc[ti], 0, 0, 0);
-            }
-        }
-        {
-            const float dk = 0.f; (void)dk;
-            bf16x8 vb[2];
-#pragma unroll
-            for (int ks = 0; ks < 2; ++ks) vb[ks] = *(const LAS bf16x8*)(VT + (16 * w + fr) * TS + 32 * ks + 8 * fg);
-#pragma unroll
-            for (int kt = 0; kt < 8; ++kt) {
-                float dsc[4];
-#pragma unroll
-                for (int j = 0; j < 4; ++j) { const int k = 16 * kt + 4 * fg + j; dsc[j] = fexp(TOT[k] + TOT[128 + k] + TOT[256 + k] + TOT[384 + k]); }
-                f32x4 sa = Sacc[kt];
-#pragma unroll
-                for (int j = 0; j < 4; ++j) sa[j] *= dsc[j];
-#pragma unroll
-                for (int ks = 0; ks < 2; ++ks) {
-                    const bf16x8 a = *(const LAS bf16x8*)(KTT + (16 * kt + fr) * TS + 32 * ks + 8 * fg);
-                    sa = __builtin_amdgcn_mfma_f32_16x16x32_bf16(a, vb[ks], sa, 0, 0, 0);
-                }
-                Sacc[kt] = sa;
-            }
+        if (PASS == 2) {
+            {
+                float bc[16];
+#pragma unroll
+                for (int i = 0; i < 4; ++i) { const f32x4 t = *(const LAS f32x4*)(BC + as * 128 + 16 * akg + 4 * i); bc[4 * i] = t.x; bc[4 * i + 1] = t.y; bc[4 * i + 2] = t.z; bc[4 * i + 3] = t.w; }
+                unsigned qw[8], kw[8];
+                float qf[16], kf[16];
+                unpack8(cq[0], *(float(*)[8])&qf[0]); unpack8(cq[1], *(float(*)[8])&qf[8]);
+                { const u32x4 k0v = *(const LAS u32x4*)(Graw + as * 128 + 16 * akg), k1v = *(const LAS u32x4*)(Graw + as * 128 + 16 * akg + 8);
+                  unpack8(k0v, *(float(*)[8])&kf[0]); unpack8(k1v, *(float(*)[8])&kf[8]); }
+#pragma unroll
+                for (int i = 0; i < 16; i += 2) {
+                    const float e0 = fexp2(bc[i]), e1 = fexp2(bc[i + 1]);
+                    const float n0 = fexp2(fminf(-bc[i], 115.f)), n1 = fexp2(fminf(-bc[i + 1], 115.f));
+                    qw[i >> 1] = pk2(qf[i] * e0, qf[i + 1] * e1);
+                    kw[i >> 1] = pk2(kf[i] * n0, kf[i + 1] * n1);
+                }
+                *(LAS u32x4*)(QT + as * QS + 16 * akg) = (u32x4){qw[0], qw[1], qw[2], qw[3]}; *(LAS u32x4*)(QT + as * QS + 16 * akg + 8) = (u32x4){qw[4], qw[5], qw[6], qw[7]};
+                *(LAS u32x4*)(KT + as * QS + 16 * akg) = (u32x4){kw[0], kw[1], kw[2], kw[3]}; *(LAS u32x4*)(KT + as * QS + 16 * akg + 8) = (u32x4){kw[4], kw[5], kw[6], kw[7]};
+            }
+            __syncthreads();
+#pragma unroll
+            for (int q2 = 0; q2 < 2; ++q2) {
+                const int id = 2 * w + q2, ti = id >> 2, si = id & 3;
+                f32x4 pacc = (f32x4){0.f, 0.f, 0.f, 0.f};
+                if (si <= ti) {
+#pragma unroll
+                    for (int ks = 0; ks < 4; ++ks) {
+                        const bf16x8 a = *(const LAS bf16x8*)(KT + (16 * si + fr) * QS + 32 * ks + 8 * fg);
+                        const bf16x8 bq = *(const LAS bf16x8*)(QT + (16 * ti + fr) * QS + 32 * ks + 8 * fg);
+                        pacc = __builtin_amdgcn_mfma_f32_16x16x32_bf16(a, bq, pacc, 0, 0, 0);
+                    }
+                }
+                const int t = 16 * ti + fr, s0 = 16 * si + 4 * fg;
+                float pv[4];
+#pragma unroll
+                for (int j = 0; j < 4; ++j) pv[j] = (s0 + j <= t) ? pacc[j] : 0.f;
+                *(LAS u32x2*)(PB + t * TS + s0) = (u32x2){pk2(pv[0], pv[1]), pk2(pv[2], pv[3])};
+            }
+#pragma unroll
+            for (int ti = 0; ti < 4; ++ti) oacc[ti] = (f32x4){0.f, 0.f, 0.f, 0.f};
+#pragma unroll
+            for (int pp = 0; pp < 4; ++pp) {
+                const u32x4 sb = pack8(Sacc[2 * pp], Sacc[2 * pp + 1]);
+                const bf16x8 bfrag = __builtin_bit_cast(bf16x8, sb);
+#pragma unroll
+                for (int ti = 0; ti < 4; ++ti) {
+                    const u32x2 lo = *(const LAS u32x2*)(QT + (16 * ti + fr) * QS + 32 * pp + 4 * fg);
+                    const u32x2 hi = *(const LAS u32x2*)(QT + (16 * ti + fr) * QS + 32 * pp + 16 + 4 * fg);
+                    const bf16x8 a = __builtin_bit_cast(bf16x8, (u32x4){lo.x, lo.y, hi.x, hi.y});
+                    oacc[ti] = __builtin_amdgcn_mfma_f32_16x16x32_bf16(a, bfrag, oacc[ti], 0, 0, 0);
+                }
+            }
+        }
+        bf16x8 vb[2];
+#pragma unroll
+        for (int ks = 0; ks < 2; ++ks) vb[ks] = *(const LAS bf16x8*)(VT + (16 * w + fr) * TS + 32 * ks + 8 * fg);
+#pragma unroll
+        for (int kt = 0; kt < 8; ++kt) {
+            const f32x4 dsc = *(const LAS f32x4*)(DK + 16 * kt + 4 * fg);
+            f32x4 sa = Sacc[kt] * dsc;
+#pragma unroll
+            for (int ks = 0; ks < 2; ++ks) {
+                const bf16x8 a = *(const LAS bf16x8*)(KTT + (16 * kt + fr) * TS + 32 * ks + 8 * fg);
+                sa = __builtin_amdgcn_mfma_f32_16x16x32_bf16(a, vb[ks], sa, 0, 0, 0);
+            }
+            Sacc[kt] = sa;
+        }
+        if (PASS == 2) {
             __syncthreads();
 #pragma unroll
             for (int ti = 0; ti < 4; ++ti) {
@@ -748,33 +787,42 @@
                     }
                 }
             }
-        }
-#pragma unroll
-        for (int ti = 0; ti < 4; ++ti)
-#pragma unroll
-            for (int j = 0; j < 4; ++j) OB[(16 * ti + 4 * fg + j) * OS + 16 * w + fr] = oacc[ti][j];
-        __syncthreads();
-        {
-            float o[16]; float ss = 0.f;
-#pragma unroll
-            for (int i = 0; i < 4; ++i) { const f32x4 t = *(const LAS f32x4*)(OB + as * OS + 16 * akg + 4 * i); o[4 * i] = t.x; o[4 * i + 1] = t.y; o[4 * i + 2] = t.z; o[4 * i + 3] = t.w; ss += (t.x * t.x + t.y * t.y) + (t.z * t.z + t.w * t.w); }
-            ss += __shfl_xor(ss, 1); ss += __shfl_xor(ss, 2); ss += __shfl_xor(ss, 4);
-            const float rstd = rsqrtf(ss * (1.f / 128.f) + EPS);
-            const size_t off = (rowbase + (size_t)c * 64 + as) * 1024 + colh + 16 * akg;
-            float gt[16]; unpack8(*(const u32x4*)(SO + off), *(float(*)[8])&gt[0]); unpack8(*(const u32x4*)(SO + off + 8), *(float(*)[8])&gt[8]);
-            const float* onw = p.in[11] + 16 * akg;
-            unsigned ow[8];
-#pragma unroll
-            for (int i = 0; i < 16; i += 2) ow[i >> 1] = pk2(o[i] * rstd * onw[i] * gt[i], o[i + 1] * rstd * onw[i + 1] * gt[i + 1]);
-            *(u32x4*)(AIN + off) = (u32x4){ow[0], ow[1], ow[2], ow[3]}; *(u32x4*)(AIN + off + 8) = (u32x4){ow[4], ow[5], ow[6], ow[7]};
-        }
-        __syncthreads();
-    }
-    float* so = p.out + O_HGP + ((size_t)b * 8 + h) * 16384;
-#pragma unroll
-    for (int kt = 0; kt < 8; ++kt)
-#pragma unroll
-        for (int j = 0; j < 4; ++j) so[(16 * kt + 4 * fg + j) * 128 + 16 * w + fr] = Sacc[kt][j];
+#pragma unroll
+            for (int ti = 0; ti < 4; ++ti)
+#pragma unroll
+                for (int j = 0; j < 4; ++j) OB[(16 * ti + 4 * fg + j) * OS + 16 * w + fr] = oacc[ti][j];
+            __syncthreads();
+            {
+                float o[16]; float ss = 0.f;
+#pragma unroll
+                for (int i = 0; i < 4; ++i) { const f32x4 t = *(const LAS f32x4*)(OB + as * OS + 16 * akg + 4 * i); o[4 * i] = t.x; o[4 * i + 1] = t.y; o[4 * i + 2] = t.z; o[4 * i + 3] = t.w; ss += (t.x * t.x + t.y * t.y) + (t.z * t.z + t.w * t.w); }
+                ss += __shfl_xor(ss, 1); ss += __shfl_xor(ss, 2); ss += __shfl_xor(ss, 4);
+                const float rstd = rsqrtf(ss * (1.f / 128.f) + EPS);
+                const size_t off = (rowbase + (size_t)c * 64 + as) * 1024 + colh + 16 * akg;
+                float gt[16]; unpack8(go[0], *(float(*)[8])&gt[0]); unpack8(go[1], *(float(*)[8])&gt[8]);
+                const float* onw = p.in[11] + 16 * akg;
+                unsigned ow[8];
+#pragma unroll
+                for (int i = 0; i < 16; i += 2) ow[i >> 1] = pk2(o[i] * rstd * onw[i] * gt[i], o[i + 1] * rstd * onw[i + 1] * gt[i + 1]);
+                *(u32x4*)(AIN + off) = (u32x4){ow[0], ow[1], ow[2], ow[3]}; *(u32x4*)(AIN + off + 8) = (u32x4){ow[4], ow[5], ow[6], ow[7]};
+            }
+        }
+    }
+    if (PASS == 1) {
+        float* hc = HC + ((size_t)bh * 3 + seg) * 16384;
+#pragma unroll
+        for (int kt = 0; kt < 8; ++kt)
+#pragma unroll
+            for (int j = 0; j < 4; ++j) hc[(16 * kt + 4 * fg0 + j) * 128 + 16 * w0 + fr0] = Sacc[kt][j];
+        if (tid0 < 128) HL[((size_t)bh * 3 + seg) * 128 + tid0] = lsum;
+    } else if (seg == NSEG - 1) {
+        float* so = p.out + O_HGP + (size_t)bh * 16384;
+#pragma unroll
+        for (int kt = 0; kt < 8; ++kt)
+#pragma unroll
+            for (int j = 0; j < 4; ++j) so[(16 * kt + 4 * fg0 + j) * 128 + 16 * w0 + fr0] = Sacc[kt][j];
+    }
+    __syncthreads();
 }
 
 DI void hgrn_sample_item(const Params& p, LAS unsigned char* lds, int bs, int h) {
@@ -794,7 +842,7 @@
 #pragma unroll
     for (int i = 0; i < 8; ++i) {
         const int k = 8 * kq + i;
-        const float f = fexp(bf2f(SG[roff + k])), kk = 1.0f - f, q = bf2f(SQ[roff + k]);
+        const float f = fexp2(bf2f(SG[roff + k])), kk = 1.0f - f, q = bf2f(SQ[roff + k]);
         const f32x4 s0 = *(const f32x4*)(S0 + (size_t)k * 128 + v4);
         const f32x4 sn = s0 * f + vv * kk;
         *(f32x4*)(S1 + (size_t)k * 128 + v4) = sn;
@@ -818,12 +866,21 @@
     __syncthreads();
 }
 
-DI void phase_hgrn(const Params& p, LAS unsigned char* lds) {
-    const int NI = 64 + MS * 8;
-    for (int it = blockIdx.x; it < NI; it += gridDim.x) {
-        if (it < 64) hgrn_prompt_item(p, lds, it >> 3, it & 7);
-        else { const int r = it - 64; hgrn_sample_item(p, lds, r >> 3, r & 7); }
-    }
+DI void phase_hgrn1(const Params& p, LAS unsigned char* lds) {
+    const int c = blockIdx.x, G = gridDim.x;
+    if (G == 256) {
+        if (c < 192) { const int bh = c / 3, seg = c % 3; hgrn_seg_item<1>(p, lds, bh >> 3, bh & 7, seg);
+            for (int i = 0; i < 3; ++i) { const int r = c + 192 * i; hgrn_sample_item(p, lds, r >> 3, r & 7); } }
+        else { for (int i = 0; i < 7; ++i) { const int r = 576 + (c - 192) * 7 + i; hgrn_sample_item(p, lds, r >> 3, r & 7); } }
+    } else {
+        for (int it = c; it < 192 + MS * 8; it += G) {
+            if (it < 192) { const int bh = it / 3, seg = it % 3; hgrn_seg_item<1>(p, lds, bh >> 3, bh & 7, seg); }
+            else { const int r = it - 192; hgrn_sample_item(p, lds, r >> 3, r & 7); }
+        }
+    }
+}
+DI void phase_hgrn2(const Params& p, LAS unsigned char* lds) {
+    for (int it = blockIdx.x; it < 256; it += gridDim.x) { const int bh = it >> 2, seg = it & 3; hgrn_seg_item<2>(p, lds, bh >> 3, bh & 7, seg); }
 }
 
 constexpr int LR_XC = 0, LR_RA = 69632, LR_IX = 103424, LR_COMP = 137216, LR_END = 141312;
@@ -1000,7 +1057,7 @@
     const int G = gridDim.x, c = blockIdx.x;
     constexpr int NM = MP / 256;
 #ifndef PHMASK
-#define PHMASK 0x7ff
+#define PHMASK 0xfff
 #endif
 #define IN(k) (((PHMASK >> (k)) & 1) && lo <= (k) && (k) < hi)
 #define SYNC(k) do { if (IN(k) && IN((k) + 1)) xcd_barrier(xbar); } while (0)
@@ -1014,37 +1071,36 @@
     RUN(1, { pg8::Order S; S.init(NM, 16, G, c, 1024, XN, (const bf16_t*)(ws + WS_WIN));
         pg8::EpiProjH E{SEG, p.in[10]}; pg8::gemm_phase(lds, S, E); skinny_proj(p, lds, 0); });
     SYNC(1);
-    RUN(2, phase_hgrn(p, lds););
+    RUN(2, phase_hgrn1(p, lds););
     SYNC(2);
-    RUN(3, { pg8::Order S; S.init(NM, 16, G, c, 1024, XN, (const bf16_t*)(ws + WS_WIN) + (size_t)4096 * 1024);
+    RUN(3, phase_hgrn2(p, lds););
+    SYNC(3);
+    RUN(4, { pg8::Order S; S.init(NM, 16, G, c, 1024, XN, (const bf16_t*)(ws + WS_WIN) + (size_t)4096 * 1024);
         pg8::EpiProjL E{SEG, p.out}; pg8::gemm_phase(lds, S, E); skinny_proj(p, lds, 1); });
-    SYNC(3);
-    RUN(4, phase_lru(p, lds););
     SYNC(4);
-    RUN(5, { pg8::Order S; S.init(NM, 4, G, c, 1024, (const bf16_t*)(ws + WS_AIN), (const bf16_t*)(ws + WS_WPA), 2, (const bf16_t*)(ws + WS_BIN), (const bf16_t*)(ws + WS_WPB));
+    RUN(5, phase_lru(p, lds););
+    SYNC(5);
+    RUN(6, { pg8::Order S; S.init(NM, 4, G, c, 1024, (const bf16_t*)(ws + WS_AIN), (const bf16_t*)(ws + WS_WPA), 2, (const bf16_t*)(ws + WS_BIN), (const bf16_t*)(ws + WS_WPB));
         pg8::EpiMerge E{SEG + (size_t)2 * MT * 1024, SEG + (size_t)3 * MT * 1024, SEG}; pg8::gemm_phase(lds, S, E); skinny_merge(p, lds); });
-    SYNC(5);
-    RUN(6, { pg8::Order S; S.init(NM, 4, G, c, 1024, SEG, (const bf16_t*)(ws + WS_WO));
+    SYNC(6);
+    RUN(7, { pg8::Order S; S.init(NM, 4, G, c, 1024, SEG, (const bf16_t*)(ws + WS_WO));
         pg8::EpiF32 E{(float*)(SEG + (size_t)2 * MT * 1024)}; pg8::gemm_phase(lds, S, E); skinny_f32(lds, SEG, 1024, (const bf16_t*)(ws + WS_WO), (float*)(SEG + (size_t)2 * MT * 1024)); });
-    SYNC(6);
-    RUN(7, phase_r1(p, (const float*)(SEG + (size_t)2 * MT * 1024), SEG););
     SYNC(7);
-    RUN(8, { pg8::Order S; S.init(NM, 22, G, c, 1024, SEG, (const bf16_t*)(ws + WS_WFI));
+    RUN(8, phase_r1(p, (const float*)(SEG + (size_t)2 * MT * 1024), SEG););
+    SYNC(8);
+    RUN(9, { pg8::Order S; S.init(NM, 22, G, c, 1024, SEG, (const bf16_t*)(ws + WS_WFI));
         pg8::EpiSwiGLU E{SEG + (size_t)MT * 1024}; pg8::gemm_phase(lds, S, E); skinny_swiglu(p, lds); });
-    SYNC(8);
-    RUN(9, { pg8::Order S; S.init(NM, 4, G, c, DFF, SEG + (size_t)MT * 1024, (const bf16_t*)(ws + WS_WFO));
+    SYNC(9);
+    RUN(10, { pg8::Order S; S.init(NM, 4, G, c, DFF, SEG + (size_t)MT * 1024, (const bf16_t*)(ws + WS_WFO));
         pg8::EpiF32 E{(float*)(ws + WS_AIN)}; pg8::gemm_phase(lds, S, E); skinny_f32(lds, SEG + (size_t)MT * 1024, DFF, (const bf16_t*)(ws + WS_WFO), (float*)(ws + WS_AIN)); });
-    SYNC(9);
-    RUN(10, phase_r2(p, (const float*)(ws + WS_AIN)););
-#ifdef EXTRA_SYNCS
-    for (int i = 0; i < EXTRA_SYNCS; ++i) xcd_barrier(xbar);
-#endif
+    SYNC(10);
+    RUN(11, phase_r2(p, (const float*)(ws + WS_AIN)););
 #undef RUN
 #undef IN
 #undef SYNC
 }
 
-constexpr int NPHASES = 11;
+constexpr int NPHASES = 12;
 #ifndef MK_PER_PHASE
 #define MK_PER_PHASE 0
 #endif
```

After: 1.137 ms. 12.9% less time.
